# Kernel optimization log

Measured on AMD Instinct MI355X. Metric: run time of the kernel, lower is better.

Reference implementation:

```python
"""Hybrid parallel-branch decoder block (DEPTH layers, here 1).

Both token mixers read the same pre-RMSNorm input through a single combined input projection:
  branch A: multi-head latent attention (low-rank q and kv compression, decoupled rotary key),
            dense causal softmax over 128-query blocks;
  branch B: DSA sparse attention: a lightweight indexer scores every visible key, each query keeps
            top-k = min(256, L/4) admissible keys, which are gathered and attended (GQA heads,
            partial rotary on the first quarter of each head).
Each branch output is multiplied by its own SiLU gate path, projected to D_MODEL, weighted by a
per-channel sigmoid merge gate computed from the input, summed, and passed through one output
projection into the residual stream.
Inputs: x (BATCH, SEQ, D_MODEL) float32, positions (BATCH, SEQ) int32, per-layer parameters stacked
with a leading DEPTH axis. Output: (BATCH, SEQ, D_MODEL).
"""
import jax, jax.numpy as jnp
from jax import lax
import numpy as np

D_MODEL = 1024
BATCH = 4
SEQ = 4096
DEPTH = 1

MLA_HEADS = 8
MLA_Q_RANK = 256
MLA_KV_RANK = 128
MLA_NOPE_DIM = 64
MLA_ROPE_DIM = 32
MLA_QK_DIM = MLA_NOPE_DIM + MLA_ROPE_DIM
MLA_V_DIM = 64
MLA_WIDTH = MLA_HEADS * MLA_V_DIM
DSA_HEADS = 8
DSA_KV_HEADS = 2
DSA_HEAD_DIM = 64
DSA_WIDTH = DSA_HEADS * DSA_HEAD_DIM
DSA_ROT_DIM = DSA_HEAD_DIM // 4
IDX_HEADS = 8
IDX_DIM = 32
IDX_ROT_DIM = IDX_DIM // 4
INDEX_TOPK_MAX = 256
ROPE_THETA = 500000.0
Q_BLOCK = 128
NORM_EPS = 1e-6

IN_SPLITS = (
    MLA_Q_RANK, MLA_KV_RANK, MLA_ROPE_DIM, MLA_WIDTH,
    DSA_HEADS * DSA_HEAD_DIM, DSA_KV_HEADS * DSA_HEAD_DIM,
    DSA_KV_HEADS * DSA_HEAD_DIM, DSA_WIDTH,
    IDX_HEADS * IDX_DIM, IDX_DIM, IDX_HEADS,
    D_MODEL, D_MODEL,
)
D_IN = sum(IN_SPLITS)


def rms_norm(x, gain):
    xf = x.astype(jnp.float32)
    y = xf * lax.rsqrt(jnp.mean(xf * xf, axis=-1, keepdims=True) + NORM_EPS)
    return (y * gain.astype(jnp.float32)).astype(x.dtype)


def rope_angles(positions, rot_dim):
    inv_freq = ROPE_THETA ** (-jnp.arange(0, rot_dim, 2, dtype=jnp.float32) / rot_dim)
    ang = positions.astype(jnp.float32)[..., None] * inv_freq
    return jnp.cos(ang), jnp.sin(ang)


def apply_rope(x, cos, sin):
    xf = x.astype(jnp.float32)
    half = xf.shape[-1] // 2
    x1, x2 = xf[..., :half], xf[..., half:]
    c, s = cos[:, :, None, :], sin[:, :, None, :]
    return jnp.concatenate([x1 * c - x2 * s, x2 * c + x1 * s], axis=-1).astype(x.dtype)


def partial_rope(x, cos, sin, rot_dim):
    return jnp.concatenate([apply_rope(x[..., :rot_dim], cos, sin), x[..., rot_dim:]], axis=-1)


def to_blocks(a):
    b, s = a.shape[0], a.shape[1]
    a = a.reshape((b, s // Q_BLOCK, Q_BLOCK) + a.shape[2:])
    return jnp.moveaxis(a, 1, 0)


def from_blocks(a):
    a = jnp.moveaxis(a, 0, 1)
    return a.reshape((a.shape[0], a.shape[1] * a.shape[2]) + a.shape[3:])


def mla_attention(q, k, v):
    s_len = q.shape[1]
    scale = MLA_QK_DIM ** -0.5
    key_pos = jnp.arange(s_len, dtype=jnp.int32)
    starts = jnp.arange(s_len // Q_BLOCK, dtype=jnp.int32) * Q_BLOCK

    def one_block(args):
        qb, start = args
        qpos = start + jnp.arange(Q_BLOCK, dtype=jnp.int32)
        sc = jnp.einsum('bqhd,bkhd->bhqk', qb, k).astype(jnp.float32) * scale
        causal = key_pos[None, :] <= qpos[:, None]
        sc = jnp.where(causal[None, None], sc, -jnp.inf)
        p = jax.nn.softmax(sc, axis=-1).astype(v.dtype)
        return jnp.einsum('bhqk,bkhd->bqhd', p, v)

    return from_blocks(lax.map(one_block, (to_blocks(q), starts)))


def dsa_attention(q, k, v, q_idx, k_idx, w_idx, k_top):
    bsz, s_len, n_heads, hd = q.shape
    n_kv = k.shape[2]
    grp = n_heads // n_kv
    scale = hd ** -0.5
    key_pos = jnp.arange(s_len, dtype=jnp.int32)
    starts = jnp.arange(s_len // Q_BLOCK, dtype=jnp.int32) * Q_BLOCK
    gather = jax.vmap(lambda kb, ib: kb[ib])

    def one_block(args):
        qb, qib, wb, start = args
        qpos = start + jnp.arange(Q_BLOCK, dtype=jnp.int32)
        rel = jax.nn.relu(jnp.einsum('bqhd,bsd->bqhs', qib, k_idx).astype(jnp.float32))
        score = jnp.einsum('bqhs,bqh->bqs', rel, wb.astype(jnp.float32))
        causal = key_pos[None, None, :] <= qpos[None, :, None]
        score = jnp.where(causal, score, -jnp.inf)
        _, sel = lax.top_k(score, k_top)
        valid = sel <= qpos[None, :, None]
        kg = gather(k, sel)
        vg = gather(v, sel)
        qg = qb.reshape(bsz, Q_BLOCK, n_kv, grp, hd)
        sc = jnp.einsum('bqkgd,bqjkd->bqkgj', qg, kg).astype(jnp.float32) * scale
        sc = jnp.where(valid[:, :, None, None, :], sc, -jnp.inf)
        p = jax.nn.softmax(sc, axis=-1).astype(v.dtype)
        o = jnp.einsum('bqkgj,bqjkd->bqkgd', p, vg)
        return o.reshape(bsz, Q_BLOCK, n_heads, hd)

    out = lax.map(one_block, (to_blocks(q), to_blocks(q_idx), to_blocks(w_idx), starts))
    return from_blocks(out)


def setup_inputs(seed: int = 0) -> dict:
    key = jax.random.key(seed)
    ks = jax.random.split(key, 20)
    f32 = jnp.float32

    def w(k, shape, fan_in):
        return jax.random.normal(k, shape, f32) * fan_in ** -0.5

    def g(k, n):
        return 1.0 + 0.01 * jax.random.normal(k, (DEPTH, n), f32)

    x = jax.random.normal(ks[0], (BATCH, SEQ, D_MODEL), f32)
    positions = jnp.broadcast_to(jnp.arange(SEQ, dtype=jnp.int32)[None, :], (BATCH, SEQ))
    return {
        'x': x,
        'positions': positions,
        'norm_gain': g(ks[1], D_MODEL),
        'w_in': w(ks[2], (DEPTH, D_MODEL, D_IN), D_MODEL),
        'b_merge': 0.01 * jax.random.normal(ks[3], (DEPTH, 2, D_MODEL), f32),
        'mla_q_norm': g(ks[4], MLA_Q_RANK),
        'mla_w_uq': w(ks[5], (DEPTH, MLA_Q_RANK, MLA_HEADS * MLA_QK_DIM), MLA_Q_RANK),
        'mla_kv_norm': g(ks[6], MLA_KV_RANK),
        'mla_w_ukv': w(ks[7], (DEPTH, MLA_KV_RANK, MLA_HEADS * (MLA_NOPE_DIM + MLA_V_DIM)), MLA_KV_RANK),
        'mla_q_gain': g(ks[8], MLA_QK_DIM),
        'mla_k_gain': g(ks[9], MLA_QK_DIM),
        'dsa_q_gain': g(ks[10], DSA_HEAD_DIM),
        'dsa_k_gain': g(ks[11], DSA_HEAD_DIM),
        'w_branch_mla': w(ks[12], (DEPTH, MLA_WIDTH, D_MODEL), MLA_WIDTH),
        'w_branch_dsa': w(ks[13], (DEPTH, DSA_WIDTH, D_MODEL), DSA_WIDTH),
        'w_out': w(ks[14], (DEPTH, D_MODEL, D_MODEL), D_MODEL),
    }


def reference(x, positions, norm_gain, w_in, b_merge, mla_q_norm, mla_w_uq, mla_kv_norm, mla_w_ukv,
              mla_q_gain, mla_k_gain, dsa_q_gain, dsa_k_gain, w_branch_mla, w_branch_dsa, w_out):
    bsz, s_len, _ = x.shape
    k_top = min(INDEX_TOPK_MAX, s_len // 4)
    offsets = [int(o) for o in np.cumsum(IN_SPLITS)[:-1]]
    cos_m, sin_m = rope_angles(positions, MLA_ROPE_DIM)
    cos_d, sin_d = rope_angles(positions, DSA_ROT_DIM)
    cos_i, sin_i = rope_angles(positions, IDX_ROT_DIM)

    for l in range(DEPTH):
        h = rms_norm(x, norm_gain[l])
        proj = h @ w_in[l]
        (c_q, c_kv, k_pe, gate_a, q_b, k_b, v_b, gate_b,
         q_i, k_i, w_i, m_a, m_b) = jnp.split(proj, offsets, axis=-1)

        q_a = (rms_norm(c_q, mla_q_norm[l]) @ mla_w_uq[l]).reshape(bsz, s_len, MLA_HEADS, MLA_QK_DIM)
        kv_a = (rms_norm(c_kv, mla_kv_norm[l]) @ mla_w_ukv[l]).reshape(
            bsz, s_len, MLA_HEADS, MLA_NOPE_DIM + MLA_V_DIM)
        k_nope, v_a = kv_a[..., :MLA_NOPE_DIM], kv_a[..., MLA_NOPE_DIM:]
        k_rope = jnp.broadcast_to(k_pe[:, :, None, :], (bsz, s_len, MLA_HEADS, MLA_ROPE_DIM))
        k_a = jnp.concatenate([k_nope, k_rope], axis=-1)
        q_a = rms_norm(q_a, mla_q_gain[l])
        k_a = rms_norm(k_a, mla_k_gain[l])
        q_a = jnp.concatenate([q_a[..., :MLA_NOPE_DIM], apply_rope(q_a[..., MLA_NOPE_DIM:], cos_m, sin_m)], axis=-1)
        k_a = jnp.concatenate([k_a[..., :MLA_NOPE_DIM], apply_rope(k_a[..., MLA_NOPE_DIM:], cos_m, sin_m)], axis=-1)
        o_a = mla_attention(q_a, k_a, v_a).reshape(bsz, s_len, MLA_WIDTH) * jax.nn.silu(gate_a)

        q_b = rms_norm(q_b.reshape(bsz, s_len, DSA_HEADS, DSA_HEAD_DIM), dsa_q_gain[l])
        k_b = rms_norm(k_b.reshape(bsz, s_len, DSA_KV_HEADS, DSA_HEAD_DIM), dsa_k_gain[l])
        v_b = v_b.reshape(bsz, s_len, DSA_KV_HEADS, DSA_HEAD_DIM)
        q_b = partial_rope(q_b, cos_d, sin_d, DSA_ROT_DIM)
        k_b = partial_rope(k_b, cos_d, sin_d, DSA_ROT_DIM)
        q_i = partial_rope(q_i.reshape(bsz, s_len, IDX_HEADS, IDX_DIM), cos_i, sin_i, IDX_ROT_DIM)
        k_i = partial_rope(k_i[:, :, None, :], cos_i, sin_i, IDX_ROT_DIM)[:, :, 0, :]
        w_i = w_i * (IDX_HEADS ** -0.5 * IDX_DIM ** -0.5)
        o_b = dsa_attention(q_b, k_b, v_b, q_i, k_i, w_i, k_top).reshape(bsz, s_len, DSA_WIDTH)
        o_b = o_b * jax.nn.silu(gate_b)

        merged = (jax.nn.sigmoid(m_a + b_merge[l, 0]) * (o_a @ w_branch_mla[l])
                  + jax.nn.sigmoid(m_b + b_merge[l, 1]) * (o_b @ w_branch_dsa[l]))
        x = x + merged @ w_out[l]
    return x
```

## Files before the change

### kernel.hip

```cpp
#include <hip/hip_runtime.h>
#include <cstdio>

typedef unsigned short bf16_t;
typedef unsigned int u32;
typedef unsigned long long u64;

constexpr int NB = 4, SEQ = 4096, NT = NB * SEQ, DM = 1024, DIN = 4552, NP = 4608;
constexpr int C_CQ = 0, C_CKV = 256, C_KPE = 384, C_KI = 416, C_WI = 448, C_GA = 512, C_QB = 1024, C_KB = 1536, C_VB = 1664,
              C_GB = 1792, C_QI = 2304, C_MA = 2560, C_MB = 3584;
constexpr size_t MiB = 1u << 20;
constexpr size_t OFF_WIN = 0, OFF_WUQ = 9 * MiB, OFF_WUKV = 9 * MiB + 512 * 1024, OFF_WBR = 10 * MiB, OFF_WOUT = 12 * MiB,
                 OFF_ROPE = 14 * MiB, OFF_WI = 17 * MiB + 512 * 1024, OFF_H = 18 * MiB, OFF_AO = 18 * MiB, OFF_PROJ = 50 * MiB,
                 OFF_KVA = 206 * MiB, OFF_MERGED = 206 * MiB, OFF_MASK = 238 * MiB, OFF_KI = 246 * MiB;
constexpr int BAR_WORDS = 3776, BAR_DONE = 3520;
constexpr int BAR_QSEL = 3632, BAR_QATT = 3648;
constexpr int BAR_P1 = 3536, BAR_P2B = 3552, BAR_SEL = 3568;
__device__ unsigned g_bar[BAR_WORDS];
constexpr int LDS_MISC = 131072 + 512;
constexpr int LDS_XCH = 131072 + 1024;
constexpr size_t OUT_QA = 0, OUT_KA = 24 * MiB;
constexpr int LDS_BYTES = 147456;
constexpr int NTHREADS = 512;

struct Params {
    const float* x; const int* pos; const float* norm_gain; const float* w_in; const float* b_merge;
    const float* mla_q_norm; const float* w_uq; const float* mla_kv_norm; const float* w_ukv;
    const float* mla_q_gain; const float* mla_k_gain; const float* dsa_q_gain; const float* dsa_k_gain;
    const float* w_br_mla; const float* w_br_dsa; const float* w_out;
    float* out; unsigned char* ws;
};

__device__ const float c_inv_freq[28] = {
    1.000000000e+00f, 4.403665960e-01f, 1.939227432e-01f, 8.539710194e-02f, 3.760603070e-02f, 1.656044088e-02f, 7.292664610e-03f, 3.211446106e-03f,
    1.414213562e-03f, 6.227724371e-04f, 2.742481884e-04f, 1.207697351e-04f, 5.318295734e-05f, 2.341999971e-05f, 1.031338525e-05f, 4.541670478e-06f,
    1.000000000e+00f, 1.939227432e-01f, 3.760603070e-02f, 7.292664610e-03f, 1.414213562e-03f, 2.742481884e-04f, 5.318295734e-05f, 1.031338525e-05f,
    1.000000000e+00f, 3.760603070e-02f, 1.414213562e-03f, 5.318295734e-05f};

__device__ __forceinline__ void wg_signal(unsigned* ctr, unsigned inc) {
    asm volatile("s_waitcnt vmcnt(0)" ::: "memory");
    __syncthreads();
    if (threadIdx.x == 0) { __builtin_amdgcn_fence(__ATOMIC_RELEASE, "agent"); asm volatile("s_waitcnt vmcnt(0)" ::: "memory");
        __hip_atomic_fetch_add(ctr, inc, __ATOMIC_RELAXED, __HIP_MEMORY_SCOPE_AGENT); }
}
__device__ __forceinline__ void wg_wait(unsigned* ctr, unsigned target) {
    if (threadIdx.x == 0) { unsigned sp = 0u;
        while (__hip_atomic_load(ctr, __ATOMIC_RELAXED, __HIP_MEMORY_SCOPE_AGENT) < target) { __builtin_amdgcn_s_sleep(2); if (++sp > (1u << 24)) break; }
        __builtin_amdgcn_fence(__ATOMIC_ACQUIRE, "agent"); asm volatile("s_waitcnt vmcnt(0)" ::: "memory"); }
    __syncthreads();
}
__device__ __forceinline__ int wg_ticket(unsigned* ctr, unsigned limit, volatile __attribute__((address_space(3))) unsigned* slot) {
    __syncthreads();
    if (threadIdx.x == 0) *slot = __hip_atomic_fetch_add(ctr, 1u, __ATOMIC_RELAXED, __HIP_MEMORY_SCOPE_AGENT);
    __syncthreads();
    const unsigned v = (unsigned)__builtin_amdgcn_readfirstlane((int)*slot);
    return v < limit ? (int)v : -1;
}
__device__ __forceinline__ unsigned ticket_issue(unsigned* ctr) {
    unsigned tv = 0u; if (threadIdx.x == 0) tv = __hip_atomic_fetch_add(ctr, 1u, __ATOMIC_RELAXED, __HIP_MEMORY_SCOPE_AGENT);
    return tv;
}
__device__ __forceinline__ unsigned ticket_collect(unsigned tv, volatile __attribute__((address_space(3))) unsigned* slot) {
    if (threadIdx.x == 0) *slot = tv;
    __syncthreads();
    return (unsigned)__builtin_amdgcn_readfirstlane((int)*slot);
}
__device__ __forceinline__ int opaque_tid() { int t = threadIdx.x; asm volatile("" : "+v"(t)); return t; }
__device__ __forceinline__ float bf2f(bf16_t v) { return __uint_as_float(((u32)v) << 16); }
__device__ __forceinline__ bf16_t f2bf(float f) { u32 u = __float_as_uint(f); return (bf16_t)((u + 0x7fffu + ((u >> 16) & 1u)) >> 16); }
__device__ __forceinline__ float wave_sum(float v) {
#pragma unroll
    for (int o = 1; o < 64; o <<= 1) v += __shfl_xor(v, o);
    return v;
}
__device__ __forceinline__ float wave_max(float v) {
#pragma unroll
    for (int o = 1; o < 64; o <<= 1) v = fmaxf(v, __shfl_xor(v, o));
    return v;
}
__device__ __forceinline__ int oldcol(int n) {
    if (n < 416) return n;
    if (n < 448) return 2464 + (n - 416);
    if (n < 456) return 2496 + (n - 448);
    if (n < 512) return -1;
    if (n < 1024) return 416 + (n - 512);
    if (n < 1536) return 928 + (n - 1024);
    if (n < 1664) return 1440 + (n - 1536);
    if (n < 1792) return 1568 + (n - 1664);
    if (n < 2304) return 1696 + (n - 1792);
    if (n < 2560) return 2208 + (n - 2304);
    if (n < 3584) return 2504 + (n - 2560);
    return 3528 + (n - 3584);
}
__device__ __forceinline__ void sincos_d(double x, double& s, double& c) {
    const double two_over_pi = 0.63661977236758134308, pio2_hi = 1.57079632679489655800e+00, pio2_lo = 6.12323399573676603587e-17;
    const double q = rint(x * two_over_pi);
    double r = fma(-q, pio2_hi, x); r = fma(-q, pio2_lo, r);
    const double r2 = r * r;
    double sp = 1.0 / 1307674368000.0;
    sp = fma(sp, r2, -1.0 / 6227020800.0);
    sp = fma(sp, r2, 1.0 / 39916800.0);
    sp = fma(sp, r2, -1.0 / 362880.0);
    sp = fma(sp, r2, 1.0 / 5040.0);
    sp = fma(sp, r2, -1.0 / 120.0);
    sp = fma(sp, r2, 1.0 / 6.0);
    sp = fma(sp, -r2, 1.0);
    const double sr = sp * r;
    double cp = 1.0 / 20922789888000.0;
    cp = fma(cp, r2, -1.0 / 87178291200.0);
    cp = fma(cp, r2, 1.0 / 479001600.0);
    cp = fma(cp, r2, -1.0 / 3628800.0);
    cp = fma(cp, r2, 1.0 / 40320.0);
    cp = fma(cp, r2, -1.0 / 720.0);
    cp = fma(cp, r2, 1.0 / 24.0);
    cp = fma(cp, r2, -0.5);
    const double cr = fma(cp, r2, 1.0);
    const int n = ((int)q) & 3;
    s = (n == 0) ? sr : (n == 1) ? cr : (n == 2) ? -sr : -cr;
    c = (n == 0) ? cr : (n == 1) ? -sr : (n == 2) ? -cr : sr;
}

__device__ __forceinline__ void unpack8(const uint4 w, float (&f)[8]) {
    f[0] = __uint_as_float(w.x << 16); f[1] = __uint_as_float(w.x & 0xffff0000u);
    f[2] = __uint_as_float(w.y << 16); f[3] = __uint_as_float(w.y & 0xffff0000u);
    f[4] = __uint_as_float(w.z << 16); f[5] = __uint_as_float(w.z & 0xffff0000u);
    f[6] = __uint_as_float(w.w << 16); f[7] = __uint_as_float(w.w & 0xffff0000u);
}

namespace pg8 {
#define PG8_LAS __attribute__((address_space(3)))
typedef unsigned short bf16_t;
typedef short bf16x8 __attribute__((ext_vector_type(8)));
typedef float f32x4 __attribute__((ext_vector_type(4)));
typedef unsigned u32x4 __attribute__((ext_vector_type(4)));
constexpr int BM = 256, BK = 64, HALF = 128, HTB = HALF * BK * 2  , STAGE_BYTES = 8 * HTB, NXCD = 8, WGM = 8;

__host__ __device__ __forceinline__ int lds_byte(int r, int c) { const int st = (r >> 4) * 2 + (c >> 5), rr = r & 15, cc = c & 31, ob = rr * 64 + cc * 2; return st * 1024 + (ob ^ (((ob >> 9) & 1) << 5)); }
__host__ __device__ __forceinline__ void stage_rc(int b, int& R, int& C) { const int st = b / 1024, sb = b % 1024, swz = sb ^ (((sb >> 9) & 1) << 5); R = (st >> 1) * 16 + swz / 64; C = (st & 1) * 32 + (swz % 64) / 2; }
__host__ __device__ __forceinline__ int perm32(int rho) { const int n = rho >> 4, i = rho & 15; return 8 * (i >> 2) + 4 * n + (i & 3); }

struct Unit { int pm, pn; };
struct Gemm { const bf16_t* A; const bf16_t* Bt; int M, N, K, lda, ldb; };

struct StaticOrder {
    int nM, nN, nwg, G, c;
    __host__ __device__ void init(int M, int N, int G_, int c_) { nM = M / BM; nN = N / BM; nwg = nM * nN; G = G_; c = c_; }
    __host__ __device__ bool next(int i, Unit& u) const {
        const long L = (long)i * G + c; if (L >= nwg) return false;
        int wgid = (int)L; { const int q = nwg / NXCD, r = nwg % NXCD, xcd = wgid % NXCD, off = wgid / NXCD; wgid = (xcd < r ? xcd * (q + 1) : r * (q + 1) + (xcd - r) * q) + off; }
        const int nig = WGM * nN, gid = wgid / nig, fm = gid * WGM, gsz = (nM - fm) < WGM ? (nM - fm) : WGM;
        u.pm = fm + ((wgid % nig) % gsz); u.pn = (wgid % nig) / gsz; return true;
    }
    __device__ __forceinline__ void a_ready(const Unit&) const {}
    __device__ __forceinline__ void done(const Unit&) const {}
};
struct ProjOrder : StaticOrder {
    unsigned* ctr;
    __device__ __forceinline__ void done(const Unit& u) const { if (ctr && u.pn >= 8 && u.pn < 12) wg_signal(ctr, 1u); }
};
struct ListOrder {
    int nM, nN, G, c, id0, id1;
    __host__ __device__ bool next(int i, Unit& u) const {
        int L; if (G > 0) { L = i * G + c; if (L >= nM * nN) return false; } else { L = i == 0 ? id0 : (i == 1 ? id1 : -1); if (L < 0) return false; }
        u.pm = L / nN; u.pn = L % nN; return true;
    }
    __device__ __forceinline__ void a_ready(const Unit&) const {}
    __device__ __forceinline__ void done(const Unit&) const {}
};


__device__ __forceinline__ unsigned cvt_pk_bf16(float lo, float hi) { unsigned r; asm volatile("v_cvt_pk_bf16_f32 %0, %1, %2" : "=v"(r) : "v"(lo), "v"(hi)); return r; }
struct EpiBf16 {
    static constexpr bool PERM = true, AFTER_DRAIN = false, MID = false;
    bf16_t* O; int ldc;
    __device__ __forceinline__ void operator()(const f32x4 (&acc)[2][2][4][2], const Unit& u, int wr, int wc, int fr, int fq) const {
        const int row0 = u.pm * BM + wr * 64 + fr, col0 = u.pn * BM + wc * 32 + 8 * fq;
#pragma unroll
        for (int ai = 0; ai < 2; ++ai)
#pragma unroll
            for (int m = 0; m < 4; ++m) { bf16_t* rowp = O + (size_t)(row0 + ai * HALF + m * 16) * ldc + col0;
#pragma unroll
                for (int bj = 0; bj < 2; ++bj) { const f32x4 v0 = acc[ai][bj][m][0], v1 = acc[ai][bj][m][1];
                    u32x4 w; w.x = cvt_pk_bf16(v0[0], v0[1]); w.y = cvt_pk_bf16(v0[2], v0[3]); w.z = cvt_pk_bf16(v1[0], v1[1]); w.w = cvt_pk_bf16(v1[2], v1[3]);
                    *(u32x4*)(rowp + bj * HALF) = w; } }
    }
};
struct EpiProj {
    static constexpr bool PERM = true, AFTER_DRAIN = false, MID = false;
    bf16_t* proj; bf16_t* kic; float* wi; const float* rope; const float* gq; const float* gkv; const float* gkb; PG8_LAS float* xch;
    __device__ __forceinline__ static void st8v(bf16_t* p, const f32x4 a, const f32x4 b) {
        u32x4 w; w.x = cvt_pk_bf16(a[0], a[1]); w.y = cvt_pk_bf16(a[2], a[3]); w.z = cvt_pk_bf16(b[0], b[1]); w.w = cvt_pk_bf16(b[2], b[3]); *(u32x4*)p = w; }
    __device__ __forceinline__ void operator()(const f32x4 (&acc)[2][2][4][2], const Unit& u, int wr, int wc, int fr, int fq) const {
        const int pn = u.pn; const int rowb = u.pm * BM + wr * 64 + fr;
        const bool normt = (pn == 0) | (pn == 1) | (pn == 6);
        if (normt) {
#pragma unroll
            for (int ai = 0; ai < 2; ++ai)
#pragma unroll
                for (int m = 0; m < 4; ++m) {
                    float s = 0.f;
#pragma unroll
                    for (int n = 0; n < 2; ++n)
#pragma unroll
                        for (int j = 0; j < 4; ++j) { s = __builtin_fmaf(acc[ai][0][m][n][j], acc[ai][0][m][n][j], s); if (pn == 0) s = __builtin_fmaf(acc[ai][1][m][n][j], acc[ai][1][m][n][j], s); }
                    s += __shfl_xor(s, 16); s += __shfl_xor(s, 32);
                    if (fq == 0) xch[(ai * HALF + wr * 64 + m * 16 + fr) * 4 + wc] = s;
                }
            asm volatile("s_waitcnt lgkmcnt(0)" ::: "memory"); __builtin_amdgcn_s_barrier(); asm volatile("" ::: "memory");
        }
#pragma unroll
        for (int ai = 0; ai < 2; ++ai)
#pragma unroll
            for (int m = 0; m < 4; ++m) {
                const int rl = ai * HALF + wr * 64 + m * 16 + fr; const size_t row = (size_t)(rowb + ai * HALF + m * 16);
                bf16_t* prow = proj + row * NP; const float* cs = rope + row * 56;
                f32x4 a0 = acc[ai][0][m][0], a1 = acc[ai][0][m][1], b0 = acc[ai][1][m][0], b1 = acc[ai][1][m][1];
                const int c = wc * 32 + 8 * fq;
                if (pn == 0) {
                    const f32x4 pp = *(const PG8_LAS f32x4*)(xch + rl * 4); const float r = rsqrtf(((pp[0] + pp[1]) + (pp[2] + pp[3])) * (1.f / 256.f) + 1e-6f);
                    const f32x4 g0 = *(const f32x4*)(gq + c), g1 = *(const f32x4*)(gq + c + 4), g2 = *(const f32x4*)(gq + 128 + c), g3 = *(const f32x4*)(gq + 128 + c + 4);
                    st8v(prow + C_CQ + c, a0 * r * g0, a1 * r * g1); st8v(prow + C_CQ + 128 + c, b0 * r * g2, b1 * r * g3);
                } else if (pn == 1) {
                    const f32x4 pp = *(const PG8_LAS f32x4*)(xch + rl * 4); const float r = rsqrtf(((pp[0] + pp[1]) + (pp[2] + pp[3])) * (1.f / 128.f) + 1e-6f);
                    const f32x4 g0 = *(const f32x4*)(gkv + c), g1 = *(const f32x4*)(gkv + c + 4);
                    st8v(prow + C_CKV + c, a0 * r * g0, a1 * r * g1);
                    if (wc == 0) st8v(prow + C_KPE + 8 * fq, b0, b1);
                    else if (wc == 1) {
                        if (fq == 0) { const f32x4 c0 = *(const f32x4*)(cs + 48), c1 = *(const f32x4*)(cs + 52);
                            const f32x4 x1 = b0, x2 = b1;
                            b0[0] = x1[0] * c0[0] - x2[0] * c0[1]; b1[0] = x2[0] * c0[0] + x1[0] * c0[1]; b0[1] = x1[1] * c0[2] - x2[1] * c0[3]; b1[1] = x2[1] * c0[2] + x1[1] * c0[3];
                            b0[2] = x1[2] * c1[0] - x2[2] * c1[1]; b1[2] = x2[2] * c1[0] + x1[2] * c1[1]; b0[3] = x1[3] * c1[2] - x2[3] * c1[3]; b1[3] = x2[3] * c1[2] + x1[3] * c1[3]; }
                        st8v(kic + row * 32 + 8 * fq, b0, b1);
                    } else if (wc == 2 && fq == 0) { *(f32x4*)(wi + row * 8) = b0 * 0.0625f; *(f32x4*)(wi + row * 8 + 4) = b1 * 0.0625f; }
                } else if (pn == 6) {
                    const f32x4 pp = *(const PG8_LAS f32x4*)(xch + rl * 4); const float tot = (wc & 2) ? (pp[2] + pp[3]) : (pp[0] + pp[1]); const float r = rsqrtf(tot * (1.f / 64.f) + 1e-6f);
                    const int d = (wc & 1) * 32 + 8 * fq;
                    const f32x4 g0 = *(const f32x4*)(gkb + d), g1 = *(const f32x4*)(gkb + d + 4);
                    a0 = a0 * r * g0; a1 = a1 * r * g1;
                    {
                        f32x4 p0, p1;
#pragma unroll
                        for (int j = 0; j < 4; ++j) { p0[j] = __shfl_xor(a0[j], 16); p1[j] = __shfl_xor(a1[j], 16); }
                        if ((wc & 1) == 0 && fq < 2) {
                            const f32x4 c0 = *(const f32x4*)(cs + 32), c1 = *(const f32x4*)(cs + 36), c2 = *(const f32x4*)(cs + 40), c3 = *(const f32x4*)(cs + 44);
                            const float sg = fq == 0 ? -1.f : 1.f;
                            a0[0] = a0[0] * c0[0] + sg * p0[0] * c0[1]; a0[1] = a0[1] * c0[2] + sg * p0[1] * c0[3]; a0[2] = a0[2] * c1[0] + sg * p0[2] * c1[1]; a0[3] = a0[3] * c1[2] + sg * p0[3] * c1[3];
                            a1[0] = a1[0] * c2[0] + sg * p1[0] * c2[1]; a1[1] = a1[1] * c2[2] + sg * p1[1] * c2[3]; a1[2] = a1[2] * c3[0] + sg * p1[2] * c3[1]; a1[3] = a1[3] * c3[2] + sg * p1[3] * c3[3];
                        }
                    }
                    st8v(prow + C_KB + (wc >> 1) * 64 + d, a0, a1);
                    st8v(prow + C_VB + c, b0, b1);
                } else if (pn == 9) {
                    if (fq == 0) { const f32x4 c0 = *(const f32x4*)(cs + 48), c1 = *(const f32x4*)(cs + 52);
#pragma unroll
                        for (int hb = 0; hb < 2; ++hb) { f32x4& x1r = hb ? b0 : a0; f32x4& x2r = hb ? b1 : a1; const f32x4 x1 = x1r, x2 = x2r;
                            x1r[0] = x1[0] * c0[0] - x2[0] * c0[1]; x2r[0] = x2[0] * c0[0] + x1[0] * c0[1]; x1r[1] = x1[1] * c0[2] - x2[1] * c0[3]; x2r[1] = x2[1] * c0[2] + x1[1] * c0[3];
                            x1r[2] = x1[2] * c1[0] - x2[2] * c1[1]; x2r[2] = x2[2] * c1[0] + x1[2] * c1[1]; x1r[3] = x1[3] * c1[2] - x2[3] * c1[3]; x2r[3] = x2[3] * c1[2] + x1[3] * c1[3]; } }
                    st8v(prow + C_QI + c, a0, a1); st8v(prow + C_QI + 128 + c, b0, b1);
                } else {
                    st8v(prow + pn * 256 + c, a0, a1); st8v(prow + pn * 256 + 128 + c, b0, b1);
                }
            }
    }
};
struct EpiKV {
    static constexpr bool PERM = true, AFTER_DRAIN = false, MID = false;
    bf16_t* ka; bf16_t* kva; const bf16_t* proj; const float* rope; const float* gk; PG8_LAS float* xch;
    __device__ __forceinline__ void operator()(const f32x4 (&acc)[2][2][4][2], const Unit& u, int wr, int wc, int fr, int fq) const {
        const int pn = u.pn; const int rowb = u.pm * BM + wr * 64 + fr;
#pragma unroll
        for (int ai = 0; ai < 2; ++ai)
#pragma unroll
            for (int m = 0; m < 4; ++m) {
                const int rl = ai * HALF + wr * 64 + m * 16 + fr; const size_t row = (size_t)(rowb + ai * HALF + m * 16);
                if (wc < 2) {
#pragma unroll
                    for (int bj = 0; bj < 2; ++bj) { float s = 0.f;
#pragma unroll
                        for (int n = 0; n < 2; ++n)
#pragma unroll
                            for (int j = 0; j < 4; ++j) s = __builtin_fmaf(acc[ai][bj][m][n][j], acc[ai][bj][m][n][j], s);
                        s += __shfl_xor(s, 16); s += __shfl_xor(s, 32);
                        if (fq == 0) xch[(rl * 2 + bj) * 4 + wc] = s; }
                } else if (wc == 2) {
                    const u32x4 w = *(const u32x4*)(proj + row * NP + C_KPE + 8 * fq);
                    const f32x4 q0 = (f32x4){__uint_as_float(w.x << 16), __uint_as_float(w.x & 0xffff0000u), __uint_as_float(w.y << 16), __uint_as_float(w.y & 0xffff0000u)};
                    const f32x4 q1 = (f32x4){__uint_as_float(w.z << 16), __uint_as_float(w.z & 0xffff0000u), __uint_as_float(w.w << 16), __uint_as_float(w.w & 0xffff0000u)};
                    float s = 0.f;
#pragma unroll
                    for (int j = 0; j < 4; ++j) { s = __builtin_fmaf(q0[j], q0[j], s); s = __builtin_fmaf(q1[j], q1[j], s); }
                    s += __shfl_xor(s, 16); s += __shfl_xor(s, 32);
                    if (fq == 0) { xch[(rl * 2 + 0) * 4 + 2] = s; xch[(rl * 2 + 1) * 4 + 2] = s; }
                }
            }
        asm volatile("s_waitcnt lgkmcnt(0)" ::: "memory"); __builtin_amdgcn_s_barrier(); asm volatile("" ::: "memory");
#pragma unroll
        for (int ai = 0; ai < 2; ++ai)
#pragma unroll
            for (int m = 0; m < 4; ++m) {
                const int rl = ai * HALF + wr * 64 + m * 16 + fr; const size_t row = (size_t)(rowb + ai * HALF + m * 16);
                f32x4 pe0 = {0.f, 0.f, 0.f, 0.f}, pe1 = {0.f, 0.f, 0.f, 0.f};
                if (wc == 2) {
                    const u32x4 w = *(const u32x4*)(proj + row * NP + C_KPE + 8 * fq);
                    pe0 = (f32x4){__uint_as_float(w.x << 16), __uint_as_float(w.x & 0xffff0000u), __uint_as_float(w.y << 16), __uint_as_float(w.y & 0xffff0000u)};
                    pe1 = (f32x4){__uint_as_float(w.z << 16), __uint_as_float(w.z & 0xffff0000u), __uint_as_float(w.w << 16), __uint_as_float(w.w & 0xffff0000u)};
                }
#pragma unroll
                for (int bj = 0; bj < 2; ++bj) {
                    const int h = 2 * pn + bj;
                    const f32x4 a0 = acc[ai][bj][m][0], a1 = acc[ai][bj][m][1];
                    if (wc >= 2) EpiProj::st8v(kva + row * 1024 + h * 128 + 64 + (wc - 2) * 32 + 8 * fq, a0, a1);
                    if (wc <= 2) {
                        const f32x4 pp = *(const PG8_LAS f32x4*)(xch + (rl * 2 + bj) * 4); const float r = rsqrtf((pp[0] + pp[1] + pp[2]) * (1.f / 96.f) + 1e-6f);
                        if (wc < 2) { const int d = wc * 32 + 8 * fq; const f32x4 g0 = *(const f32x4*)(gk + d), g1 = *(const f32x4*)(gk + d + 4);
                            EpiProj::st8v(ka + row * 768 + h * 96 + d, a0 * r * g0, a1 * r * g1);
                        } else {
                            const int d = 64 + 8 * fq; const f32x4 g0 = *(const f32x4*)(gk + d), g1 = *(const f32x4*)(gk + d + 4);
                            f32x4 y0 = pe0 * r * g0, y1 = pe1 * r * g1, p0, p1;
#pragma unroll
                            for (int j = 0; j < 4; ++j) { p0[j] = __shfl_xor(y0[j], 32); p1[j] = __shfl_xor(y1[j], 32); }
                            const float* cs = rope + row * 56 + (fq & 1) * 16;
                            const f32x4 c0 = *(const f32x4*)(cs), c1 = *(const f32x4*)(cs + 4), c2 = *(const f32x4*)(cs + 8), c3 = *(const f32x4*)(cs + 12);
                            const float sg = fq < 2 ? -1.f : 1.f;
                            y0[0] = y0[0] * c0[0] + sg * p0[0] * c0[1]; y0[1] = y0[1] * c0[2] + sg * p0[1] * c0[3]; y0[2] = y0[2] * c1[0] + sg * p0[2] * c1[1]; y0[3] = y0[3] * c1[2] + sg * p0[3] * c1[3];
                            y1[0] = y1[0] * c2[0] + sg * p1[0] * c2[1]; y1[1] = y1[1] * c2[2] + sg * p1[1] * c2[3]; y1[2] = y1[2] * c3[0] + sg * p1[2] * c3[1]; y1[3] = y1[3] * c3[2] + sg * p1[3] * c3[3];
                            EpiProj::st8v(ka + row * 768 + h * 96 + d, y0, y1);
                        }
                    }
                }
            }
    }
};
__device__ __forceinline__ float expneg_c(float v) { return __expf(-__builtin_fminf(__builtin_fmaxf(v, -80.f), 80.f)); }
struct EpiGate2 {
    static constexpr bool PERM = true, AFTER_DRAIN = false, MID = true;
    bf16_t* O; const bf16_t* proj; const float* bias;
    __device__ __forceinline__ void mid(f32x4 (&acc)[2][2][4][2], const Unit& u, int wr, int wc, int fr, int fq) const {
        int row0 = u.pm * BM + wr * 64 + fr, col0 = u.pn * BM + wc * 32 + 8 * fq;
        asm volatile("" : "+v"(row0), "+v"(col0));
#pragma unroll
        for (int bj = 0; bj < 2; ++bj) { const int col = col0 + bj * HALF;
            f32x4 ba[2], bb[2];
#pragma unroll
            for (int n = 0; n < 2; ++n) { ba[n] = *(const f32x4*)(bias + col + 4 * n); bb[n] = *(const f32x4*)(bias + 1024 + col + 4 * n); }
#pragma unroll
            for (int ai = 0; ai < 2; ++ai) {
                u32x4 wa[4], wb[4];
#pragma unroll
                for (int m = 0; m < 4; ++m) { const size_t row = (size_t)(row0 + ai * HALF + m * 16); wa[m] = *(const u32x4*)(proj + row * NP + C_MA + col); wb[m] = *(const u32x4*)(proj + row * NP + C_MB + col); }
#pragma unroll
                for (int m = 0; m < 4; ++m) {
#pragma unroll
                    for (int e = 0; e < 4; ++e) {
                        const float ea0 = expneg_c(__uint_as_float(wa[m][e] << 16) + ba[e >> 1][(2 * e) & 3]), ea1 = expneg_c(__uint_as_float(wa[m][e] & 0xffff0000u) + ba[e >> 1][(2 * e + 1) & 3]);
                        const float eb0 = expneg_c(__uint_as_float(wb[m][e] << 16) + bb[e >> 1][(2 * e) & 3]), eb1 = expneg_c(__uint_as_float(wb[m][e] & 0xffff0000u) + bb[e >> 1][(2 * e + 1) & 3]);
                        acc[ai][bj][m][e >> 1][(2 * e) & 3] *= (1.f + eb0) * __builtin_amdgcn_rcpf(1.f + ea0);
                        acc[ai][bj][m][e >> 1][(2 * e + 1) & 3] *= (1.f + eb1) * __builtin_amdgcn_rcpf(1.f + ea1);
                    } }
                asm volatile("" ::: "memory"); }
        }
    }
    __device__ __forceinline__ void operator()(const f32x4 (&acc)[2][2][4][2], const Unit& u, int wr, int wc, int fr, int fq) const {
        const int row0 = u.pm * BM + wr * 64 + fr, col0 = u.pn * BM + wc * 32 + 8 * fq;
#pragma unroll
        for (int bj = 0; bj < 2; ++bj) { const int col = col0 + bj * HALF;
            f32x4 bb[2];
#pragma unroll
            for (int n = 0; n < 2; ++n) bb[n] = *(const f32x4*)(bias + 1024 + col + 4 * n);
            u32x4 wbq[8];
#pragma unroll
            for (int q = 0; q < 8; ++q) { const size_t row = (size_t)(row0 + (q >> 2) * HALF + (q & 3) * 16); wbq[q] = *(const u32x4*)(proj + row * NP + C_MB + col); }
#pragma unroll
            for (int q = 0; q < 8; ++q) { const size_t row = (size_t)(row0 + (q >> 2) * HALF + (q & 3) * 16); const u32x4 wb = wbq[q]; u32x4 w;
#pragma unroll
                    for (int e = 0; e < 4; ++e) {
                        const float g0 = __builtin_amdgcn_rcpf(1.f + expneg_c(__uint_as_float(wb[e] << 16) + bb[e >> 1][(2 * e) & 3])), g1 = __builtin_amdgcn_rcpf(1.f + expneg_c(__uint_as_float(wb[e] & 0xffff0000u) + bb[e >> 1][(2 * e + 1) & 3]));
                        w[e] = cvt_pk_bf16(acc[q >> 2][bj][q & 3][e >> 1][(2 * e) & 3] * g0, acc[q >> 2][bj][q & 3][e >> 1][(2 * e + 1) & 3] * g1);
                    }
                    *(u32x4*)(O + row * 1024 + col) = w; }
        }
    }
};
struct EpiResid {
    static constexpr bool PERM = true, AFTER_DRAIN = false, MID = false;
    float* out; const float* x;
    __device__ __forceinline__ void operator()(const f32x4 (&acc)[2][2][4][2], const Unit& u, int wr, int wc, int fr, int fq) const {
        const int row0 = u.pm * BM + wr * 64 + fr, col0 = u.pn * BM + wc * 32 + 8 * fq;
#pragma unroll
        for (int ai = 0; ai < 2; ++ai)
#pragma unroll
            for (int m = 0; m < 4; ++m) { const size_t row = (size_t)(row0 + ai * HALF + m * 16);
#pragma unroll
                for (int bj = 0; bj < 2; ++bj) { const size_t o = row * 1024 + col0 + bj * HALF;
                    *(f32x4*)(out + o) = *(const f32x4*)(x + o) + acc[ai][bj][m][0];
                    *(f32x4*)(out + o + 4) = *(const f32x4*)(x + o + 4) + acc[ai][bj][m][1]; } }
    }
};

template <class Epi, class Sched, bool ALIGN_EPI = false, bool SP2 = false>
__device__ __forceinline__ void gemm_phase(PG8_LAS unsigned char* lds, const Gemm g, const Sched& S, const Epi& E) {
    const int tid = opaque_tid(), wid = __builtin_amdgcn_readfirstlane(tid >> 6), lane = tid & 63, wr = wid >> 2, wc = wid & 3, fr = lane & 15, fq = lane >> 4;
    int K = g.K; asm volatile("" : "+s"(K));
    const int nt = K / BK;
    unsigned voffA[2], voffB[2];
#pragma unroll
    for (int i = 0; i < 2; ++i) { int R, C; stage_rc(tid * 16 + i * 8192, R, C); const int Rb = Epi::PERM ? ((R & ~31) + perm32(R & 31)) : R;
        voffA[i] = (unsigned)(R * g.lda + C) * 2u; voffB[i] = (unsigned)(Rb * g.ldb + C) * 2u; }
    const size_t kstep = (size_t)(BK * 2);
    const size_t hstepA = (size_t)HALF * g.lda * 2, hstepB = (size_t)HALF * g.ldb * 2;
    const size_t tstepA = 2 * hstepA, tstepB = 2 * hstepB;
    const unsigned ldsw = (unsigned)wid * 1024u;
    const int aoff = lds_byte(wr * 64 + fr, fq * 8), boff = lds_byte(wc * 32 + fr, fq * 8);
#define PG8_SA(b, h) (((b) * 2 + (h)) * HTB)
#define PG8_SB(b, h) ((4 + (b) * 2 + (h)) * HTB)
#define PG8_STAGE(bufoff, gbase, voff) do { _Pragma("unroll") for (int _i = 0; _i < 2; ++_i) \
        __builtin_amdgcn_global_load_lds((const unsigned*)((const char*)(gbase) + (voff)[_i]), (PG8_LAS unsigned*)(lds + (bufoff) + ldsw + _i * 8192), 16, 0, 0); } while (0)
#define PG8_LDA(dst, b, h) do { _Pragma("unroll") for (int m = 0; m < 4; ++m) _Pragma("unroll") for (int k = 0; k < 2; ++k) dst[m][k] = *(const PG8_LAS bf16x8*)(lds + PG8_SA(b, h) + aoff + m * 2048 + k * 1024); } while (0)
#define PG8_LDB(dst, b, h) do { _Pragma("unroll") for (int n = 0; n < 2; ++n) _Pragma("unroll") for (int k = 0; k < 2; ++k) dst[n][k] = *(const PG8_LAS bf16x8*)(lds + PG8_SB(b, h) + boff + n * 2048 + k * 1024); } while (0)
#define PG8_MMA(ai, bj, At, Bt) do { __builtin_amdgcn_s_setprio(1); _Pragma("unroll") for (int m = 0; m < 4; ++m) _Pragma("unroll") for (int n = 0; n < 2; ++n) _Pragma("unroll") for (int k = 0; k < 2; ++k) \
        acc[ai][bj][m][n] = __builtin_amdgcn_mfma_f32_16x16x32_bf16(Bt[n][k], At[m][k], acc[ai][bj][m][n], 0, 0, 0); __builtin_amdgcn_s_setprio(0); } while (0)
#define PG8_WAIT_V(n) asm volatile("s_waitcnt vmcnt(" #n ")" ::: "memory")
#define PG8_WAIT_L(n) asm volatile("s_waitcnt lgkmcnt(" #n ")" ::: "memory")
#define PG8_BAR __builtin_amdgcn_s_barrier()
#define PG8_SCHED __builtin_amdgcn_sched_barrier(0)
    Unit cur, nxt; int ui = 0;
    if (!S.next(0, cur)) return;
    f32x4 acc[2][2][4][2];
#pragma unroll
    for (int a = 0; a < 2; ++a)
#pragma unroll
        for (int b = 0; b < 2; ++b)
#pragma unroll
            for (int m = 0; m < 4; ++m)
#pragma unroll
                for (int n = 0; n < 2; ++n) acc[a][b][m][n] = (f32x4){0.f, 0.f, 0.f, 0.f};
    bf16x8 At[4][2], B0[2][2], B1[2][2];
    const char* cA = (const char*)g.A + (size_t)cur.pm * tstepA; const char* cB = (const char*)g.Bt + (size_t)cur.pn * tstepB;
    S.a_ready(cur);
    if constexpr (SP2) {
        PG8_STAGE(PG8_SB(0, 0), cB, voffB); PG8_STAGE(PG8_SB(0, 1), cB + hstepB, voffB); PG8_STAGE(PG8_SA(0, 0), cA, voffA); PG8_STAGE(PG8_SA(0, 1), cA + hstepA, voffA);
        if (wr == 1) PG8_BAR;
        PG8_WAIT_V(2); PG8_BAR;
        PG8_STAGE(PG8_SB(1, 0), cB + kstep, voffB); PG8_STAGE(PG8_SA(1, 0), cA + kstep, voffA); PG8_STAGE(PG8_SB(1, 1), cB + hstepB + kstep, voffB);
        PG8_WAIT_V(6); PG8_BAR;
    } else {
        PG8_STAGE(PG8_SB(0, 0), cB, voffB); PG8_STAGE(PG8_SA(0, 0), cA, voffA); PG8_STAGE(PG8_SB(0, 1), cB + hstepB, voffB); PG8_STAGE(PG8_SA(0, 1), cA + hstepA, voffA);
        if (wr == 1) PG8_BAR;
        PG8_WAIT_V(4); PG8_BAR;
        PG8_STAGE(PG8_SB(1, 0), cB + kstep, voffB); PG8_STAGE(PG8_SA(1, 0), cA + kstep, voffA); PG8_STAGE(PG8_SB(1, 1), cB + hstepB + kstep, voffB);
        PG8_WAIT_V(6); PG8_BAR;
    }
    for (;;) {
        const bool has_next = S.next(ui + 1, nxt);
        const char* nA = has_next ? (const char*)g.A + (size_t)nxt.pm * tstepA : cA; const char* nB = has_next ? (const char*)g.Bt + (size_t)nxt.pn * tstepB : cB;
        for (int t = 0; t < nt; t += 2) {
            if constexpr (Epi::MID) { if (t == (nt >> 1)) E.mid(acc, cur, wr, wc, fr, fq); }
            const bool last = (t == nt - 2);
            const char* a1 = cA + (size_t)(t + 1) * kstep;
            const char* a2 = last ? nA : cA + (size_t)(t + 2) * kstep; const char* b2 = last ? nB : cB + (size_t)(t + 2) * kstep;
            const char* a3 = a2 + kstep; const char* b3 = b2 + kstep;
            if (last && has_next) S.a_ready(nxt);
            if constexpr (SP2) {
            PG8_LDB(B0, 0, 0); PG8_LDB(B1, 0, 1); PG8_SCHED; PG8_LDA(At, 0, 0); PG8_STAGE(PG8_SA(1, 1), a1 + hstepA, voffA);
            PG8_WAIT_V(8); PG8_WAIT_L(0); PG8_BAR; PG8_MMA(0, 0, At, B0); PG8_MMA(0, 1, At, B1); PG8_BAR; PG8_SCHED;
            PG8_LDA(At, 0, 1); PG8_STAGE(PG8_SB(0, 0), b2, voffB); PG8_STAGE(PG8_SB(0, 1), b2 + hstepB, voffB); PG8_STAGE(PG8_SA(0, 0), a2, voffA);
            PG8_WAIT_V(8); PG8_WAIT_L(0); PG8_BAR; PG8_MMA(1, 0, At, B0); PG8_MMA(1, 1, At, B1); PG8_BAR; PG8_SCHED;
            PG8_LDB(B0, 1, 0); PG8_LDB(B1, 1, 1); PG8_SCHED; PG8_LDA(At, 1, 0); PG8_STAGE(PG8_SA(0, 1), a2 + hstepA, voffA);
            PG8_WAIT_V(8); PG8_WAIT_L(0); PG8_BAR; PG8_MMA(0, 0, At, B0); PG8_MMA(0, 1, At, B1); PG8_BAR; PG8_SCHED;
            PG8_LDA(At, 1, 1); PG8_STAGE(PG8_SB(1, 0), b3, voffB); PG8_STAGE(PG8_SB(1, 1), b3 + hstepB, voffB); PG8_STAGE(PG8_SA(1, 0), a3, voffA);
            PG8_WAIT_V(8); PG8_WAIT_L(0); PG8_BAR; PG8_MMA(1, 0, At, B0); PG8_MMA(1, 1, At, B1); PG8_BAR; PG8_SCHED;
            } else {
            PG8_LDB(B0, 0, 0); PG8_SCHED; PG8_LDA(At, 0, 0); PG8_STAGE(PG8_SA(1, 1), a1 + hstepA, voffA);
            PG8_WAIT_L(8); PG8_BAR; PG8_WAIT_L(0); PG8_MMA(0, 0, At, B0); PG8_BAR; PG8_SCHED;
            PG8_LDB(B1, 0, 1); PG8_STAGE(PG8_SB(0, 0), b2, voffB);
            PG8_BAR; PG8_WAIT_L(0); PG8_MMA(0, 1, At, B1); PG8_BAR;
            PG8_LDA(At, 0, 1); PG8_STAGE(PG8_SA(0, 0), a2, voffA);
            PG8_BAR; PG8_WAIT_L(0); PG8_MMA(1, 0, At, B0); PG8_BAR; PG8_SCHED;
            PG8_STAGE(PG8_SB(0, 1), b2 + hstepB, voffB);
            PG8_WAIT_V(6); PG8_BAR; PG8_MMA(1, 1, At, B1); PG8_BAR;
            PG8_LDB(B0, 1, 0); PG8_SCHED; PG8_LDA(At, 1, 0); PG8_STAGE(PG8_SA(0, 1), a2 + hstepA, voffA);
            PG8_WAIT_L(8); PG8_BAR; PG8_WAIT_L(0); PG8_MMA(0, 0, At, B0); PG8_BAR; PG8_SCHED;
            PG8_LDB(B1, 1, 1); PG8_STAGE(PG8_SB(1, 0), b3, voffB);
            PG8_BAR; PG8_WAIT_L(0); PG8_MMA(0, 1, At, B1); PG8_BAR;
            PG8_LDA(At, 1, 1); PG8_STAGE(PG8_SA(1, 0), a3, voffA);
            PG8_BAR; PG8_WAIT_L(0); PG8_MMA(1, 0, At, B0); PG8_BAR; PG8_SCHED;
            PG8_STAGE(PG8_SB(1, 1), b3 + hstepB, voffB);
            PG8_WAIT_V(6); PG8_BAR; PG8_MMA(1, 1, At, B1); PG8_BAR;
            }
        }
        if constexpr (ALIGN_EPI) { if (wr == 0) PG8_BAR; }
        if constexpr (!Epi::AFTER_DRAIN) { E(acc, cur, wr, wc, fr, fq); S.done(cur); }
        if (!has_next) break;
#pragma unroll
        for (int a = 0; a < 2; ++a)
#pragma unroll
            for (int b = 0; b < 2; ++b)
#pragma unroll
                for (int m = 0; m < 4; ++m)
#pragma unroll
                    for (int n = 0; n < 2; ++n) acc[a][b][m][n] = (f32x4){0.f, 0.f, 0.f, 0.f};
        cur = nxt; cA = nA; cB = nB; ++ui;
        if constexpr (ALIGN_EPI) { if (wr == 1) PG8_BAR; }
    }
    PG8_WAIT_V(0);
    if constexpr (!ALIGN_EPI) { if (wr == 0) PG8_BAR; }
    PG8_BAR;
    if constexpr (Epi::AFTER_DRAIN) { E.fused(acc, cur, wr, wc, fr, fq, lds, wid, lane); S.done(cur); }
#undef PG8_SA
#undef PG8_SB
#undef PG8_STAGE
#undef PG8_LDA
#undef PG8_LDB
#undef PG8_MMA
#undef PG8_WAIT_V
#undef PG8_WAIT_L
#undef PG8_BAR
#undef PG8_SCHED
}
}

namespace att {
typedef short bf16x8 __attribute__((ext_vector_type(8)));
typedef short s16x4 __attribute__((ext_vector_type(4)));
typedef float f32x16 __attribute__((ext_vector_type(16)));
typedef unsigned u32x4 __attribute__((ext_vector_type(4)));
typedef float f32x2_t __attribute__((ext_vector_type(2))); typedef __bf16 bf16x2_t __attribute__((ext_vector_type(2)));
typedef __attribute__((address_space(3))) const char* lds_cptr;
typedef short v4i16_t __attribute__((ext_vector_type(4)));
#define ASBAR() __builtin_amdgcn_sched_barrier(0)
#define APIN(x) asm volatile("" : "+v"(x))
#define AMFMA(a, b, c) __builtin_amdgcn_mfma_f32_32x32x16_bf16(a, b, c, 0, 0, 0)
#define AWAIT_BAR(N) asm volatile("s_waitcnt vmcnt(" #N ") lgkmcnt(0)\n\ts_barrier" ::: "memory")
#define AMX3(a, b, c) __builtin_fmaxf(__builtin_fmaxf((a), (b)), (c))
__device__ __forceinline__ int crow(int r, int hi) { return (r & 3) + 8 * (r >> 2) + 4 * hi; }
__device__ __forceinline__ void glds16(const void* gsrc, unsigned lds_dst) { unsigned keep;
    asm volatile("s_mov_b32 %0, m0\n\ts_mov_b32 m0, %2\n\ts_nop 0\n\tglobal_load_lds_dwordx4 %1, off\n\ts_mov_b32 m0, %0" : "=&s"(keep) : "v"(gsrc), "s"(lds_dst) : "memory"); }
__device__ __forceinline__ unsigned cvtpk_s(float lo, float hi) { f32x2_t v = {lo, hi}; bf16x2_t b = __builtin_convertvector(v, bf16x2_t); return __builtin_bit_cast(unsigned, b); }
__device__ __forceinline__ void kload2(bf16x8* kf, lds_cptr kp, int j) { kf[2 * j] = *(const __attribute__((address_space(3))) bf16x8*)(kp + j * 2048); kf[2 * j + 1] = *(const __attribute__((address_space(3))) bf16x8*)(kp + j * 2048 + 512); }
__device__ __forceinline__ bf16x8 kfrag(lds_cptr kp, int f) { return *(const __attribute__((address_space(3))) bf16x8*)(kp + (f >> 1) * 2048 + (f & 1) * 512); }
__device__ __forceinline__ s16x4 vtr(lds_cptr p) { return __builtin_bit_cast(s16x4, __builtin_amdgcn_ds_read_tr16_b64_v4i16((__attribute__((address_space(3))) v4i16_t*)p)); }
__device__ __forceinline__ void wait_bar_n(int n) {
    if (n <= 0) AWAIT_BAR(0); else if (n == 1) AWAIT_BAR(1); else if (n == 2) AWAIT_BAR(2); else if (n == 3) AWAIT_BAR(3); else if (n == 4) AWAIT_BAR(4); else AWAIT_BAR(5);
}
__device__ __forceinline__ void cmask(f32x16& p0, f32x16& p1, int jb, int qrel, int hi) {
    const int kb = 64 * jb + 4 * hi;
#pragma unroll
    for (int r = 0; r < 16; ++r) { const int kv = kb + (r & 3) + 8 * (r >> 2); if (kv > qrel) p0[r] = -INFINITY; if (kv + 32 > qrel) p1[r] = -INFINITY; } }
__device__ __forceinline__ float silu_f(float g) { return g / (1.f + __expf(-g)); }

template <int DQK> struct Geo {
    static constexpr int ND0 = DQK / 16, NKF = 2 * ND0, KSLOT = (DQK / 8) * 1024, VSLOT = 8192;
    static constexpr int LDS_K = 0, LDS_V = 4 * KSLOT, LDS_WS = LDS_V + 3 * VSLOT, LDS_OST = LDS_WS + 2048, LDS_BYTES = LDS_OST + 8 * 4096;
};
typedef const __attribute__((address_space(4))) u64* cu64p;
#define exp2_msel2(A, B, MA, MB) do { float a_ = (A), b_ = (B); \
    asm("v_exp_f32 %0, %0\n\tv_exp_f32 %1, %1\n\tv_cndmask_b32 %0, 0, %0, %2\n\tv_cndmask_b32 %1, 0, %1, %3" : "+v"(a_), "+v"(b_) : "s"(MA), "s"(MB)); (A) = a_; (B) = b_; } while (0)
template <int DQK, int PQ, int PK, int PV, int PO, int PG, int MODE, class NextQ>
__device__ __forceinline__ void attn_unit(const int qb, const bf16_t* Qb, const bf16_t* Kb, const bf16_t* Vb, bf16_t* Ob, const bf16_t* Gb, char* shm, const u64* Mb, const float* rope_b, const float* qgain,
                                          bf16x8 (&qpre)[6], const bool use_pre, NextQ& nq) {
    typedef Geo<DQK> G;
    constexpr int ND0 = G::ND0, KSLOT = G::KSLOT, VSLOT = G::VSLOT, LDS_K = G::LDS_K, LDS_V = G::LDS_V, LDS_WS = G::LDS_WS, LDS_OST = G::LDS_OST;
    constexpr float THRL = 8.f;
    int tid = threadIdx.x; asm volatile("" : "+v"(tid));
    const int lane = tid & 63, r32 = lane & 31, hi = lane >> 5; const int wid = __builtin_amdgcn_readfirstlane(tid >> 6);
    const int q0 = qb * 256, NT = (q0 + 256) / 64;
    const bf16_t* Qw = Qb + (long)(q0 + wid * 32) * PQ;
    const unsigned lds0 = (unsigned)(uintptr_t)shm;
    float* wsf = (float*)(shm + LDS_WS) + wid * 64;
    const int nkp = (DQK == 96 && wid < 4) ? 2 : 1;
    const bf16_t* ksrc = Kb + (long)lane * PK + wid * 8;
    const bf16_t* vsrc = Vb + (long)(16 * (wid & 3) + (lane >> 2)) * PV + (wid >> 2) * 32 + (lane & 3) * 8;
    const unsigned kdst = lds0 + LDS_K + wid * 1024, vdst = lds0 + LDS_V + wid * 1024;
#define DMA_K(t, sl) do { glds16(ksrc + (long)(t) * 64 * PK, (unsigned)__builtin_amdgcn_readfirstlane(kdst + (sl) * KSLOT)); \
        if (nkp == 2) glds16(ksrc + (long)(t) * 64 * PK + 64, (unsigned)__builtin_amdgcn_readfirstlane(kdst + (sl) * KSLOT + 8192)); } while (0)
#define DMA_V(t, sl) glds16(vsrc + (long)(t) * 64 * PV, (unsigned)__builtin_amdgcn_readfirstlane(vdst + (sl) * VSLOT))
    const lds_cptr shm3 = (lds_cptr)shm;
    const lds_cptr kp0 = shm3 + LDS_K + hi * 1024 + r32 * 16;
    const lds_cptr vp0 = shm3 + LDS_V + ((lane >> 4) & 1) * 32 + (lane & 3) * 8 + (4 * hi + ((lane & 15) >> 2)) * 64;
    DMA_K(0, 0); DMA_V(0, 0); DMA_K(1, 1);
    bf16x8 qr[ND0];
#pragma unroll
    for (int d0 = 0; d0 < ND0; ++d0) qr[d0] = use_pre ? qpre[d0] : *reinterpret_cast<const bf16x8*>(&Qw[(long)r32 * PQ + d0 * 16 + hi * 8]);
    {
        float v[ND0][8]; float ss = 0.f;
#pragma unroll
        for (int d0 = 0; d0 < ND0; ++d0)
#pragma unroll
            for (int e = 0; e < 8; ++e) { v[d0][e] = __uint_as_float(((unsigned)(unsigned short)qr[d0][e]) << 16); ss = __builtin_fmaf(v[d0][e], v[d0][e], ss); }
        ss += __shfl_xor(ss, 32);
        const float rn = rsqrtf(ss * (1.f / DQK) + 1e-6f);
        constexpr float QS = (DQK == 96) ? 0.14724445f : 0.18033688f;
#pragma unroll
        for (int d0 = 0; d0 < ND0; ++d0)
#pragma unroll
            for (int e = 0; e < 8; ++e) v[d0][e] = v[d0][e] * rn * qgain[16 * d0 + 8 * hi + e] * QS;
        const float* cs = rope_b + (size_t)(q0 + wid * 32 + r32) * 56;
        if (DQK == 96) {
            float4 c4[4];
#pragma unroll
            for (int i = 0; i < 4; ++i) c4[i] = *(const float4*)(cs + hi * 16 + 4 * i);
            const float cc[8] = {c4[0].x, c4[0].z, c4[1].x, c4[1].z, c4[2].x, c4[2].z, c4[3].x, c4[3].z}, sn[8] = {c4[0].y, c4[0].w, c4[1].y, c4[1].w, c4[2].y, c4[2].w, c4[3].y, c4[3].w};
#pragma unroll
            for (int e = 0; e < 8; ++e) { const float a = v[ND0 - 2][e], bb = v[ND0 - 1][e]; v[ND0 - 2][e] = a * cc[e] - bb * sn[e]; v[ND0 - 1][e] = bb * cc[e] + a * sn[e]; }
        } else {
            float4 c4[4];
#pragma unroll
            for (int i = 0; i < 4; ++i) c4[i] = *(const float4*)(cs + 32 + 4 * i);
            const float cc[8] = {c4[0].x, c4[0].z, c4[1].x, c4[1].z, c4[2].x, c4[2].z, c4[3].x, c4[3].z}, sn[8] = {c4[0].y, c4[0].w, c4[1].y, c4[1].w, c4[2].y, c4[2].w, c4[3].y, c4[3].w};
#pragma unroll
            for (int e = 0; e < 8; ++e) { const float pr = __shfl_xor(v[0][e], 32); v[0][e] = hi == 0 ? v[0][e] * cc[e] - pr * sn[e] : v[0][e] * cc[e] + pr * sn[e]; }
        }
#pragma unroll
        for (int d0 = 0; d0 < ND0; ++d0)
#pragma unroll
            for (int e = 0; e < 8; e += 2) { const unsigned pk = cvtpk_s(v[d0][e], v[d0][e + 1]); qr[d0][e] = (short)(pk & 0xffffu); qr[d0][e + 1] = (short)(pk >> 16); }
    }
    float mhat = 0.f, l_reg = 0.f; f32x16 o[2], negm;
    { float z = 0.f; asm volatile("" : "+v"(z));
#pragma unroll
      for (int r = 0; r < 16; ++r) { o[0][r] = z; o[1][r] = z; negm[r] = z; } asm volatile("" : "+v"(negm)); }
    const int qrel = wid * 32 + r32; bool resc = false;
    const cu64p mwave = (cu64p)(uintptr_t)(Mb + (size_t)(qb * 8 + wid) * 16);
#define MLOAD(m0, m1, t) do { if (MODE == 1) { const cu64p mp_ = mwave + (size_t)(2 * (t)) * 2048; \
        _Pragma("unroll") for (int r = 0; r < 16; ++r) { m0[r] = mp_[r]; m1[r] = mp_[2048 + r]; } } } while (0)
    f32x16 pA0, pA1, pB0, pB1; bf16x8 kf[2 * ND0]; s16x4 vlo[8], vhi[8]; u32x4 pw[4];
    int sl_prev = 0, sl_cur = 0, sl_next = 1;
#define ROT() do { sl_prev = sl_cur; sl_cur = sl_next; sl_next = (sl_next == 2) ? 0 : sl_next + 1; } while (0)
#define RESC() do { if (resc) { asm volatile("s_waitcnt lgkmcnt(0)" ::: "memory"); \
        _Pragma("unroll") for (int d_ = 0; d_ < 2; ++d_) _Pragma("unroll") for (int r = 0; r < 16; ++r) o[d_][r] *= wsf[crow(r, hi)]; } } while (0)
#define CMASKT(C0, C1, t) do { if (MODE == 0) { const int jb_ = (t) - (NT - 4); if (jb_ >= 0) cmask(C0, C1, jb_, qrel, hi); } } while (0)
#define DECIDE(C0, C1) do { float a_ = AMX3(C0[0], C0[1], C1[0]), b_ = AMX3(C0[2], C0[3], C1[1]); a_ = AMX3(a_, C1[2], C1[3]); \
        _Pragma("unroll") for (int r = 4; r < 16; r += 4) { a_ = AMX3(a_, C0[r], C0[r + 1]); b_ = AMX3(b_, C0[r + 2], C0[r + 3]); a_ = AMX3(a_, C1[r], C1[r + 1]); b_ = AMX3(b_, C1[r + 2], C1[r + 3]); } \
        float rm_ = __builtin_fmaxf(a_, b_); { auto rr_ = __builtin_amdgcn_permlane32_swap(__float_as_uint(rm_), __float_as_uint(rm_), false, false); rm_ = __builtin_fmaxf(__uint_as_float(rr_[0]), __uint_as_float(rr_[1])); } \
        resc = false; \
        if (__builtin_expect(__any(rm_ > THRL), 0)) { const float dl_ = __builtin_fmaxf(rm_, 0.f); mhat += dl_; \
            _Pragma("unroll") for (int r = 0; r < 16; ++r) { C0[r] -= dl_; C1[r] -= dl_; } \
            _Pragma("unroll") for (int r = 0; r < 16; ++r) negm[r] = -mhat; asm volatile("" : "+v"(negm)); \
            const float f_ = __builtin_amdgcn_exp2f(-dl_); l_reg *= f_; if (hi == 0) wsf[r32] = f_; resc = true; } } while (0)
    DMA_K(2, 2);
    wait_bar_n(1 + 2 * nkp);
    {
        const lds_cptr kb = kp0;
#pragma unroll
        for (int d0 = 0; d0 < ND0; ++d0) {
            const bf16x8 b0 = *(const __attribute__((address_space(3))) bf16x8*)(kb + d0 * 2048);
            const bf16x8 b1 = *(const __attribute__((address_space(3))) bf16x8*)(kb + d0 * 2048 + 512);
            if (d0 == 0) { pA0 = AMFMA(b0, qr[0], negm); pA1 = AMFMA(b1, qr[0], negm); }
            else { pA0 = AMFMA(b0, qr[d0], pA0); pA1 = AMFMA(b1, qr[d0], pA1); }
        }
    }
    CMASKT(pA0, pA1, 0);
    DECIDE(pA0, pA1);
    if (MODE == 1) { u64 m0[16], m1[16]; MLOAD(m0, m1, 0);
#pragma unroll
        for (int r = 0; r < 16; r += 2) { exp2_msel2(pA0[r], pA0[r + 1], m0[r], m0[r + 1]); exp2_msel2(pA1[r], pA1[r + 1], m1[r], m1[r + 1]); } }
    else {
#pragma unroll
        for (int r = 0; r < 16; ++r) { pA0[r] = __builtin_amdgcn_exp2f(pA0[r]); pA1[r] = __builtin_amdgcn_exp2f(pA1[r]); } }
    wait_bar_n(0);
    RESC();
    DMA_K(3, 3); DMA_V(1, 1);
    ROT();
#pragma unroll
    for (int f = 0; f < 4; ++f) kf[f] = kfrag(kp0 + 1 * KSLOT, f);
#define PELM(P0, P1, i) (((i) < 16) ? P0[(i) & 15] : P1[(i) & 15])
#define VFR(i) (bf16x8){vlo[i][0], vlo[i][1], vlo[i][2], vlo[i][3], vhi[i][0], vhi[i][1], vhi[i][2], vhi[i][3]}
#define VRD(i) do { vlo[i] = vtr(vp_ + (((i) >> 2) * 4096 + ((i) & 3) * 1024)); vhi[i] = vtr(vp_ + (((i) >> 2) * 4096 + ((i) & 3) * 1024 + 512)); } while (0)
#define STEP(C0, C1, P0, P1, t, GK, GV, GL) do { ASBAR(); \
        const lds_cptr vp_ = vp0 + sl_prev * VSLOT; const lds_cptr kpc_ = kp0 + ((t) & 3) * KSLOT; const lds_cptr kpn_ = kp0 + (((t) + 1) & 3) * KSLOT; \
        float sacc = P0[0] + P0[1]; u64 m0_[16], m1_[16]; MLOAD(m0_, m1_, t); \
        _Pragma("unroll") for (int g = 0; g < 2 * ND0; ++g) { \
            if (g < 8) { VRD(((g) >> 1) + 4 * ((g) & 1)); } \
            if (g + 4 < 2 * ND0) { kf[g + 4] = kfrag(kpc_, g + 4); } \
            ASBAR(); \
            if ((g & 1) == 0) { C0 = AMFMA(kf[g], qr[g >> 1], (g < 2) ? negm : C0); } else { C1 = AMFMA(kf[g], qr[g >> 1], (g < 2) ? negm : C1); } \
            if (g < 8) { sacc += PELM(P0, P1, 4 * g + 2); sacc += PELM(P0, P1, 4 * g + 3); if (g < 7) { sacc += PELM(P0, P1, 4 * g + 4); sacc += PELM(P0, P1, 4 * g + 5); } APIN(sacc); \
                pw[g >> 1][2 * (g & 1)] = cvtpk_s(PELM(P0, P1, 4 * g), PELM(P0, P1, 4 * g + 1)); pw[g >> 1][2 * (g & 1) + 1] = cvtpk_s(PELM(P0, P1, 4 * g + 2), PELM(P0, P1, 4 * g + 3)); APIN(pw[g >> 1]); } \
            ASBAR(); } \
        l_reg += sacc; \
        if (GK) { DMA_K((t) + 3, ((t) + 3) & 3); } if (GV) { DMA_V((t) + 1, sl_next); } \
        CMASKT(C0, C1, t); \
        DECIDE(C0, C1); \
        ASBAR(); \
        _Pragma("unroll") for (int i = 0; i < 8; ++i) { \
            if ((GL) && i >= 4) { kf[i - 4] = kfrag(kpn_, i - 4); ASBAR(); } \
            o[i & 1] = AMFMA(__builtin_bit_cast(bf16x8, pw[i >> 1]), VFR((i >> 1) + 4 * (i & 1)), o[i & 1]); \
            if (MODE == 1) { if (i < 4) { exp2_msel2(C0[4 * i], C0[4 * i + 1], m0_[4 * i], m0_[4 * i + 1]); exp2_msel2(C0[4 * i + 2], C0[4 * i + 3], m0_[4 * i + 2], m0_[4 * i + 3]); APIN(C0); } \
                             else { exp2_msel2(C1[4 * i - 16], C1[4 * i - 15], m1_[4 * i - 16], m1_[4 * i - 15]); exp2_msel2(C1[4 * i - 14], C1[4 * i - 13], m1_[4 * i - 14], m1_[4 * i - 13]); APIN(C1); } } \
            else if (i < 4) { _Pragma("unroll") for (int e = 0; e < 4; ++e) { C0[4 * i + e] = __builtin_amdgcn_exp2f(C0[4 * i + e]); } APIN(C0); } \
            else { _Pragma("unroll") for (int e = 0; e < 4; ++e) { C1[4 * i - 16 + e] = __builtin_amdgcn_exp2f(C1[4 * i - 16 + e]); } APIN(C1); } \
            ASBAR(); } \
    } while (0)
#define ENDW(tt) do { if ((tt) + 3 < NT) wait_bar_n(nkp + 1); else if ((tt) + 2 < NT) wait_bar_n(1); else wait_bar_n(0); } while (0)
    int t = 1;
    for (; t + 5 < NT; t += 2) {
        STEP(pB0, pB1, pA0, pA1, t, true, true, true);     wait_bar_n(nkp + 1); RESC(); ROT();
        STEP(pA0, pA1, pB0, pB1, t + 1, true, true, true); wait_bar_n(nkp + 1); RESC(); ROT();
    }
    for (; t + 1 < NT; t += 2) {
        STEP(pB0, pB1, pA0, pA1, t, (t + 3 < NT), (t + 1 < NT), (t + 1 < NT));       ENDW(t);     RESC(); ROT();
        STEP(pA0, pA1, pB0, pB1, t + 1, (t + 4 < NT), (t + 2 < NT), (t + 2 < NT));   ENDW(t + 1); RESC(); ROT();
    }
    nq.issue();
    STEP(pB0, pB1, pA0, pA1, NT - 1, false, false, false); RESC();
    const bf16_t* qnext; int pqn, nd0n; nq.draw(qnext, pqn, nd0n);
    if (qnext) { const bf16_t* qn_ = qnext + (long)(wid * 32 + r32) * pqn + hi * 8;
#pragma unroll
        for (int d0 = 0; d0 < 6; ++d0) if (d0 < nd0n) qpre[d0] = *reinterpret_cast<const bf16x8*>(qn_ + d0 * 16); }
    u32x4 gq[4];
    { const bf16_t* Gw_ = Gb + (long)(q0 + wid * 32) * PG;
#pragma unroll
      for (int i = 0; i < 4; ++i) gq[i] = *(const u32x4*)(Gw_ + (long)(i * 8 + (lane >> 3)) * PG + (lane & 7) * 8); }
    {
        float sacc = pB0[0] + pB0[1];
#pragma unroll
        for (int r = 2; r < 16; ++r) sacc += pB0[r];
#pragma unroll
        for (int r = 0; r < 16; ++r) sacc += pB1[r];
        l_reg += sacc;
#pragma unroll
        for (int g = 0; g < 8; ++g) { pw[g >> 1][2 * (g & 1)] = cvtpk_s(PELM(pB0, pB1, 4 * g), PELM(pB0, pB1, 4 * g + 1)); pw[g >> 1][2 * (g & 1) + 1] = cvtpk_s(PELM(pB0, pB1, 4 * g + 2), PELM(pB0, pB1, 4 * g + 3)); }
        const lds_cptr vp_ = vp0 + sl_cur * VSLOT;
#pragma unroll
        for (int i = 0; i < 8; ++i) VRD(i);
#pragma unroll
        for (int i = 0; i < 8; ++i) o[i & 1] = AMFMA(__builtin_bit_cast(bf16x8, pw[i >> 1]), VFR((i >> 1) + 4 * (i & 1)), o[i & 1]);
    }
    { auto rr = __builtin_amdgcn_permlane32_swap(__float_as_uint(l_reg), __float_as_uint(l_reg), false, false); l_reg = __uint_as_float(rr[0]) + __uint_as_float(rr[1]); }
    if (hi == 0) wsf[32 + r32] = l_reg; asm volatile("s_waitcnt lgkmcnt(0)" ::: "memory");
    float rli[16];
#pragma unroll
    for (int r = 0; r < 16; ++r) rli[r] = __builtin_amdgcn_rcpf(wsf[32 + crow(r, hi)]);
    {
        bf16_t* stg = (bf16_t*)(shm + LDS_OST) + wid * 2048;
#pragma unroll
        for (int r = 0; r < 16; ++r) { const int orow = crow(r, hi);
#pragma unroll
            for (int d0 = 0; d0 < 2; ++d0) stg[orow * 64 + d0 * 32 + r32] = f2bf(o[d0][r] * rli[r]); }
        asm volatile("s_waitcnt lgkmcnt(0)" ::: "memory");
        bf16_t* Ow = Ob + (long)(q0 + wid * 32) * PO;
#pragma unroll
        for (int i = 0; i < 4; ++i) { const int row = i * 8 + (lane >> 3), ch = lane & 7;
            const u32x4 v = *(const u32x4*)(stg + row * 64 + ch * 8); const u32x4 g = gq[i]; u32x4 w;
#pragma unroll
            for (int e = 0; e < 4; ++e) { const float lo = __uint_as_float(v[e] << 16) * silu_f(__uint_as_float(g[e] << 16)), hh = __uint_as_float(v[e] & 0xffff0000u) * silu_f(__uint_as_float(g[e] & 0xffff0000u)); w[e] = cvtpk_s(lo, hh); }
            *(u32x4*)(Ow + (long)row * PO + ch * 8) = w; }
    }
    asm volatile("s_waitcnt lgkmcnt(0)\n\ts_barrier" ::: "memory");
#undef MLOAD
#undef DMA_K
#undef DMA_V
#undef ROT
#undef RESC
#undef CMASKT
#undef DECIDE
#undef PELM
#undef VFR
#undef VRD
#undef STEP
#undef ENDW
}
}

namespace sel {
typedef short bf16x8 __attribute__((ext_vector_type(8)));
typedef float f32x16 __attribute__((ext_vector_type(16)));
constexpr int CAP = 64;
constexpr int L_HIST = 0, L_CS = 65536, L_CI = 73728, L_MASK = 81920, L_STAT = 98304, L_SEG = 100352, L_B = 102400, L_QUOTA = 102528, L_ABOVE = 102656, L_TLO = 102784, L_THI = 102912,
              L_CC = 103040, L_FAIL = 103168  , L_QI = 103424  , L_W = 104448  , L_BYTES = 104480;
__device__ __forceinline__ int crow(int r, int hi) { return (r & 3) + 8 * (r >> 2) + 4 * hi; }
__device__ __forceinline__ void score_tile_k(f32x16& sc, const bf16x8 (&qf)[8][2], const float (&w)[8], const bf16x8 k0, const bf16x8 k1) {
#pragma unroll
    for (int r = 0; r < 16; ++r) sc[r] = 0.f;
#pragma unroll
    for (int hh = 0; hh < 8; hh += 4) {
        f32x16 x[4];
#pragma unroll
        for (int h = 0; h < 4; ++h) { x[h] = __builtin_amdgcn_mfma_f32_32x32x16_bf16(k0, qf[hh + h][0], (f32x16){}, 0, 0, 0); x[h] = __builtin_amdgcn_mfma_f32_32x32x16_bf16(k1, qf[hh + h][1], x[h], 0, 0, 0); }
#pragma unroll
        for (int h = 0; h < 4; ++h)
#pragma unroll
            for (int r = 0; r < 16; ++r) { const float xv = x[h][r]; const int xi = __float_as_int(xv); sc[r] = __builtin_fmaf(w[hh + h], __int_as_float(xi > 0 ? xi : 0), sc[r]); }
        __builtin_amdgcn_sched_barrier(0);
    }
}
__device__ __forceinline__ void score_tile(f32x16& sc, const bf16x8 (&qf)[8][2], const float (&w)[8], const bf16_t* kig, int r32, int hi) {
    const bf16x8 k0 = *(const bf16x8*)(kig + r32 * 32 + hi * 8), k1 = *(const bf16x8*)(kig + r32 * 32 + 16 + hi * 8);
    score_tile_k(sc, qf, w, k0, k1);
}
#define SEL_GLOOP_BEGIN() { const bf16_t* kp_ = kib + (size_t)wid * 1024 + r32 * 32 + hi * 8; bf16x8 kn0_ = *(const bf16x8*)kp_, kn1_ = *(const bf16x8*)(kp_ + 16); \
    for (int g = wid; g <= qblk; g += 8) { const bf16x8 kc0_ = kn0_, kc1_ = kn1_; kp_ += 8 * 1024; if (g + 8 <= qblk) { kn0_ = *(const bf16x8*)kp_; kn1_ = *(const bf16x8*)(kp_ + 16); } \
        score_tile_k(sc, qf, w, kc0_, kc1_);
#define SEL_GLOOP_END() } }
__device__ __forceinline__ int key18_of(float s, float iw, float c0) { const float f = __builtin_amdgcn_fmed3f(__builtin_fmaf(s, iw, c0), 0.f, 262143.f); return (int)f; }
__device__ __forceinline__ int bin10_of(float s, float iw1, float c1) { const float f = __builtin_amdgcn_fmed3f(__builtin_fmaf(s, iw1, c1), 0.f, 1023.99609375f); return (int)f; }
__device__ __forceinline__ void scan_top(const unsigned short* h16, int nseg, int* seg_s, const int* cum0_s, int* B_out, int* above_out, int* cnt_out, int tid) {
    { const int q = tid & 31, seg = tid >> 5; if (seg < nseg) { int s = 0;
#pragma unroll 8
        for (int i = 0; i < 64; ++i) s += h16[((seg * 64 + i) * 32) + q];
        seg_s[q * 16 + seg] = s; } }
    __syncthreads();
    if (tid < 32) {
        int cum = cum0_s ? cum0_s[tid] : 0;
        int cseg[16];
#pragma unroll
        for (int i = 0; i < 16; ++i) cseg[i] = (i < nseg) ? seg_s[tid * 16 + i] : 0;
        int sg = 0; bool found = false;
#pragma unroll
        for (int i = 15; i >= 1; --i) { if (i < nseg) { const bool hit = !found && (cum + cseg[i] >= 256); if (hit) { sg = i; found = true; } if (!found) cum += cseg[i]; } }
        int bb = -1, cb = 0; bool fb = false;
#pragma unroll 1
        for (int ch = 3; ch >= 0; --ch) {
            int cv[16];
#pragma unroll
            for (int i = 0; i < 16; ++i) cv[i] = h16[(sg * 64 + ch * 16 + i) * 32 + tid];
#pragma unroll
            for (int i = 15; i >= 0; --i) { const bool hit = !fb && (cum + cv[i] >= 256); if (hit) { bb = sg * 64 + ch * 16 + i; cb = cv[i]; fb = true; } if (!fb) cum += cv[i]; }
        }
        B_out[tid] = bb; above_out[tid] = cum; cnt_out[tid] = cb;
    }
    __syncthreads();
}

__device__ __forceinline__ unsigned sel_unit(const int b, const int qblk, const bf16_t* proj, const bf16_t* ki, const float* wi, u64* M64, unsigned char* smem, unsigned* qctr, volatile __attribute__((address_space(3))) unsigned* slot) {
    unsigned* hist = (unsigned*)(smem + L_HIST); float* cs = (float*)(smem + L_CS); int* ci = (int*)(smem + L_CI); u64* mask = (u64*)(smem + L_MASK); unsigned* mask32 = (unsigned*)(smem + L_MASK);
    float* stat = (float*)(smem + L_STAT); int* seg_s = (int*)(smem + L_SEG); int* B_s = (int*)(smem + L_B); int* quota_s = (int*)(smem + L_QUOTA); int* above_s = (int*)(smem + L_ABOVE);
    int* tlo_s = (int*)(smem + L_TLO); int* thi_s = (int*)(smem + L_THI); unsigned* cc = (unsigned*)(smem + L_CC); int* flag_s = (int*)(smem + L_FAIL); int* failq = (int*)(smem + L_FAIL + 16);
    int* cnt_s = (int*)(smem + L_STAT);
    int tid = threadIdx.x; asm volatile("" : "+v"(tid));
    const int lane = tid & 63, r32 = lane & 31, hi = lane >> 5; const int wid = __builtin_amdgcn_readfirstlane(tid >> 6);
    const size_t trow = (size_t)b * SEQ + qblk * 32 + r32;
    const bf16_t* kib = ki + (size_t)b * SEQ * 32;
    const int gend = (qblk | 7) + 1;
    const bool topk = qblk >= 8;
    for (int i = tid; i < gend * 32; i += NTHREADS) mask32[i] = 0u;
    unsigned zz = 0u; asm volatile("" : "+v"(zz));
    if (topk) for (int i = tid; i < 4096; i += NTHREADS) ((uint4*)hist)[i] = make_uint4(zz, zz, zz, zz);
    if (tid < 32) { cc[tid] = 0u; failq[tid] = 0; }
    if (tid < 4) flag_s[tid] = 0;
    bf16x8 qf[8][2]; float w[8];
#pragma unroll
    for (int h = 0; h < 8; ++h) { qf[h][0] = *(const bf16x8*)(proj + trow * NP + C_QI + h * 32 + hi * 8); qf[h][1] = *(const bf16x8*)(proj + trow * NP + C_QI + h * 32 + 16 + hi * 8); w[h] = wi[trow * 8 + h]; }
    float iw = 0.f, c0 = 0.f; int Tlo = 0x7fffffff, Thi = -1;
    f32x16 sc;
    const unsigned hadd = (r32 & 1) ? 0x10000u : 1u; const unsigned hoff = (unsigned)(r32 >> 1) * 4u;
    if (topk) {
        score_tile(sc, qf, w, kib + (size_t)wid * 32 * 32, r32, hi);
        float s1 = 0.f, s2 = 0.f;
#pragma unroll
        for (int r = 0; r < 16; ++r) { s1 += sc[r]; s2 = __builtin_fmaf(sc[r], sc[r], s2); }
        s1 += __shfl_xor(s1, 32); s2 += __shfl_xor(s2, 32);
        if (hi == 0) { stat[(wid * 32 + r32) * 2] = s1; stat[(wid * 32 + r32) * 2 + 1] = s2; }
        __syncthreads();
        { float a1 = 0.f, a2 = 0.f;
#pragma unroll
          for (int ww = 0; ww < 8; ++ww) { a1 += stat[(ww * 32 + r32) * 2]; a2 += stat[(ww * 32 + r32) * 2 + 1]; }
          const float mu = a1 * (1.f / 256.f); float var = a2 * (1.f / 256.f) - mu * mu; var = __builtin_fmaxf(var, 0.f);
          const float sd = __builtin_sqrtf(var); const float lo = mu - 6.f * sd; iw = sd > 0.f ? 262144.f / (12.f * sd) : 0.f; c0 = -lo * iw; }
        const float iw1 = iw * (1.f / 256.f), c1 = c0 * (1.f / 256.f);
        SEL_GLOOP_BEGIN()
            if (g == qblk) {
#pragma unroll
                for (int r = 0; r < 16; ++r) { const int bin = bin10_of(sc[r], iw1, c1); if (crow(r, hi) <= r32) atomicAdd((unsigned*)((unsigned char*)hist + (bin << 6) + hoff), hadd); }
            } else {
#pragma unroll
                for (int r = 0; r < 16; ++r) { const int bin = bin10_of(sc[r], iw1, c1); atomicAdd((unsigned*)((unsigned char*)hist + (bin << 6) + hoff), hadd); }
            }
        SEL_GLOOP_END()
        __syncthreads();
        scan_top((const unsigned short*)hist, 16, seg_s, nullptr, B_s, above_s, cnt_s, tid);
        if (tid < 32) {
            const int Bf = B_s[tid];
            quota_s[tid] = 256 - above_s[tid]; tlo_s[tid] = Bf * 256; thi_s[tid] = Bf * 256 + 255;
            if (Bf <= 0 || Bf >= 1023) { failq[tid] = 1; flag_s[1] = 1; }
            else if (cnt_s[tid] > CAP) flag_s[0] = 1;
        }
        __syncthreads();
        if (flag_s[0] != 0) {
            const int Bq = B_s[r32];
            __syncthreads();
            for (int i = tid; i < 1024; i += NTHREADS) ((uint4*)hist)[i] = make_uint4(zz, zz, zz, zz);
            __syncthreads();
            SEL_GLOOP_BEGIN()
                const bool diag = (g == qblk);
#pragma unroll
                for (int r = 0; r < 16; ++r) {
                    const bool valid = !diag || (crow(r, hi) <= r32);
                    const int k18 = key18_of(sc[r], iw, c0); const int sub = k18 & 255;
                    if (valid && (k18 >> 8) == Bq) atomicAdd((unsigned*)((unsigned char*)hist + (sub << 6) + hoff), hadd);
                }
            SEL_GLOOP_END()
            __syncthreads();
            scan_top((const unsigned short*)hist, 4, seg_s, above_s, tlo_s  , quota_s  , cnt_s, tid);
            if (tid < 32 && failq[tid] == 0) {
                const int B2 = tlo_s[tid], ab = quota_s[tid];
                if (B2 < 0 || cnt_s[tid] > CAP) { failq[tid] = 1; flag_s[1] = 1; }
                quota_s[tid] = 256 - ab; tlo_s[tid] = B_s[tid] * 256 + B2; thi_s[tid] = B_s[tid] * 256 + B2;
            }
            __syncthreads();
        }
        Tlo = tlo_s[r32]; Thi = thi_s[r32];
        if (failq[r32] != 0) { Tlo = 0x7fffffff; Thi = 0x7fffffff; }
    } else { __syncthreads(); }
    const unsigned twid = (unsigned)(Thi - Tlo);
#define SEL_P2_BODY(VALID) do { \
        _Pragma("unroll") for (int r = 0; r < 16; ++r) { \
            const int k16 = topk ? key18_of(sc[r], iw, c0) : 0; \
            const u64 m = __ballot((VALID) && k16 > Thi); \
            if (lane == r) mine = m; \
            if ((VALID) && (unsigned)(k16 - Tlo) <= twid) { const unsigned slot = atomicAdd(&cc[r32], 1u); if (slot < (unsigned)CAP) { cs[r32 * CAP + slot] = sc[r]; ci[r32 * CAP + slot] = g * 32 + crow(r, hi); } } \
        } } while (0)
    SEL_GLOOP_BEGIN()
        u64 mine = 0ull;
        if (g == qblk) SEL_P2_BODY(crow(r, hi) <= r32); else SEL_P2_BODY(true);
        if (lane < 16) mask[g * 16 + lane] = mine;
    SEL_GLOOP_END()
#undef SEL_P2_BODY
    __syncthreads();
    if (topk) {
        for (int qq = 0; qq < 4; ++qq) {
            const int q = wid * 4 + qq; int c = (int)cc[q]; c = c < CAP ? c : CAP; const int quo = quota_s[q];
            const float si = lane < c ? cs[q * CAP + lane] : 0.f; const int ii = lane < c ? ci[q * CAP + lane] : 0; int rank = 0;
            for (int j = 0; j < c; ++j) { const float sj = cs[q * CAP + j]; const int ij = ci[q * CAP + j]; rank += (sj > si || (sj == si && ij < ii)) ? 1 : 0; }
            if (lane < c && rank < quo) { const int g = ii >> 5, ko = ii & 31, r = (ko & 3) + 4 * (ko >> 3), hh = (ko >> 2) & 1; atomicOr(&mask32[(g * 16 + r) * 2 + hh], 1u << q); }
        }
        if (flag_s[1] != 0) {
            u64* keys = (u64*)smem; float* qi_s = (float*)(smem + L_QI); float* w_s = (float*)(smem + L_W);
            for (int qq = 0; qq < 32; ++qq) {
                if (failq[qq] == 0) continue;
                const size_t t = (size_t)b * SEQ + qblk * 32 + qq; const int n = qblk * 32 + qq + 1;
                __syncthreads();
                if (tid < 256) qi_s[tid] = bf2f(proj[t * NP + C_QI + tid]);
                if (tid < 8) w_s[tid] = wi[t * 8 + tid];
                __syncthreads();
                int Npad = 512; while (Npad < n) Npad <<= 1;
                for (int s = tid; s < Npad; s += NTHREADS) {
                    u64 key = 0;
                    if (s < n) {
                        const bf16_t* kr = kib + (size_t)s * 32; float kv[32];
#pragma unroll
                        for (int d = 0; d < 32; d += 8) { float f[8]; unpack8(*(const uint4*)(kr + d), f);
#pragma unroll
                            for (int i = 0; i < 8; ++i) kv[d + i] = f[i]; }
                        float scv = 0.f;
#pragma unroll
                        for (int h = 0; h < 8; ++h) { float d = 0.f;
#pragma unroll
                            for (int i = 0; i < 32; ++i) d = fmaf(qi_s[h * 32 + i], kv[i], d);
                            scv = fmaf(w_s[h], fmaxf(d, 0.f), scv); }
                        u32 ub = __float_as_uint(scv); ub = (ub & 0x80000000u) ? ~ub : (ub | 0x80000000u);
                        key = ((u64)ub << 32) | (u64)(0xFFFFFFFFu - (u32)s);
                    }
                    keys[s] = key;
                }
                __syncthreads();
                for (int kk = 2; kk <= Npad; kk <<= 1)
                    for (int j = kk >> 1; j > 0; j >>= 1) {
                        for (int i = tid; i < Npad; i += NTHREADS) {
                            const int ixj = i ^ j;
                            if (ixj > i) { const u64 a = keys[i], c = keys[ixj]; const bool desc = (i & kk) == 0; if (desc ? (a < c) : (a > c)) { keys[i] = c; keys[ixj] = a; } }
                        }
                        __syncthreads();
                    }
                if (tid < 256) { const int ii = (int)(0xFFFFFFFFu - (u32)(keys[tid] & 0xFFFFFFFFull)); const int g = ii >> 5, ko = ii & 31, r = (ko & 3) + 4 * (ko >> 3), hh = (ko >> 2) & 1; atomicOr(&mask32[(g * 16 + r) * 2 + hh], 1u << qq); }
            }
        }
    }
    __syncthreads();
    const unsigned tv = ticket_issue(qctr);
    u64* dst = M64 + (size_t)b * 128 * 128 * 16;
    for (int i = tid; i < gend * 16; i += NTHREADS) { const int g = i >> 4, r = i & 15; dst[((size_t)g * 128 + qblk) * 16 + r] = mask[i]; }
    return ticket_collect(tv, slot);
}
}

#define GAS __attribute__((address_space(1)))
#define LAS __attribute__((address_space(3)))
typedef GAS unsigned gu32;
typedef GAS unsigned long long gu64;
#define RLX_AGENT __ATOMIC_RELAXED, __HIP_MEMORY_SCOPE_AGENT
#define XB_TMO      128
#define XB_XCNT(j)  (256  + 64 * (j))
#define XB_XSUB(j)  (1280 + 64 * (j))
#define XB_XGEN(j)  (2304 + 64 * (j))
#define XB_TOP      3328
#define XB_TOPGEN   3392
#define XCD_BAR_WORDS 3456
#define XB_SPIN_CAP (1u << 18)

__device__ __forceinline__ unsigned xb_ld(unsigned* p)              { return __hip_atomic_load(p, __ATOMIC_RELAXED, __HIP_MEMORY_SCOPE_AGENT); }
__device__ __forceinline__ unsigned xb_add(unsigned* p, unsigned v) { return __hip_atomic_fetch_add(p, v, __ATOMIC_RELAXED, __HIP_MEMORY_SCOPE_AGENT); }
__device__ __forceinline__ unsigned xb_xcc_id() { return (unsigned)__builtin_amdgcn_s_getreg((3 << 11) | 20) & 0xFu; }
#define XB_SPIN(cond, bar) do { unsigned _sp = 0; while (cond) { __builtin_amdgcn_s_sleep(1); \
    if ((++_sp & 255u) == 0u) { if (xb_ld(&(bar)[XB_TMO])) break; if (_sp > XB_SPIN_CAP) { atomicAdd(&(bar)[XB_TMO], 1u); break; } } } } while (0)

struct XcdBarrier {
    unsigned* bar; unsigned x;
    volatile LAS unsigned* st;
};

__device__ __forceinline__ XcdBarrier xcd_barrier_post(unsigned* bar, volatile LAS unsigned* st) {
    XcdBarrier b; b.bar = bar; b.x = xb_xcc_id(); b.st = st;
    if (threadIdx.x == 0) (void)xb_add(&bar[XB_XCNT(b.x)], 1u);
    return b;
}
__device__ __forceinline__ void xcd_barrier_complete(unsigned* bar, unsigned x, unsigned& nloc, unsigned& nx) {
    const unsigned G = gridDim.x * gridDim.y * gridDim.z;
    unsigned sum, cnt, mine, sp = 0u;
    for (;;) {
        sum = 0u; cnt = 0u; mine = 0u;
#pragma unroll
        for (unsigned j = 0; j < 16; ++j) { const unsigned c = xb_ld(&bar[XB_XCNT(j)]); sum += c; cnt += (c > 0u) ? 1u : 0u; mine = (j == x) ? c : mine; }
        if (sum == G) break;
        __builtin_amdgcn_s_sleep(1);
        if ((++sp & 255u) == 0u) { if (xb_ld(&bar[XB_TMO])) break; if (sp > XB_SPIN_CAP) { atomicAdd(&bar[XB_TMO], 1u); break; } }
    }
    nloc = mine > 0u ? mine : 1u; nx = cnt > 0u ? cnt : 1u;
}

__device__ __forceinline__ void xcd_barrier(const XcdBarrier& b) {
    asm volatile("s_waitcnt vmcnt(0)" ::: "memory");
    __syncthreads();
    if (threadIdx.x == 0) {
        unsigned* bar = b.bar;
        __builtin_amdgcn_s_waitcnt(0);
        unsigned nloc = b.st[0], nx = b.st[1];
        if (nloc == 0u) { xcd_barrier_complete(bar, b.x, nloc, nx); b.st[0] = nloc; b.st[1] = nx; }
        const unsigned old = xb_add(&bar[XB_XSUB(b.x)], 1u);
        const unsigned gen = old / nloc;
        if (old + 1u == (gen + 1u) * nloc) {
            __builtin_amdgcn_fence(__ATOMIC_RELEASE, "agent");
            asm volatile("s_waitcnt vmcnt(0)" ::: "memory");
            const unsigned og = xb_add(&bar[XB_TOP], 1u);
            const unsigned tg = og / nx;
            if (og + 1u == (tg + 1u) * nx) xb_add(&bar[XB_TOPGEN], 1u);
            else XB_SPIN(xb_ld(&bar[XB_TOPGEN]) == tg, bar);
            __builtin_amdgcn_fence(__ATOMIC_ACQUIRE, "agent");
            xb_add(&bar[XB_XGEN(b.x)], 1u);
            asm volatile("s_waitcnt vmcnt(0)" ::: "memory");
        } else {
            XB_SPIN(xb_ld(&bar[XB_XGEN(b.x)]) == gen, bar);
            __builtin_amdgcn_fence(__ATOMIC_ACQUIRE, "agent");
            asm volatile("s_waitcnt vmcnt(0)" ::: "memory");
        }
    }
    __syncthreads();
}


template <bool PERMUTE>
__device__ __forceinline__ void transpose_item(const float* W, int ldw, int N, bf16_t* WT, int ldt, int koff, float* scr, int item, int lane) {
    const int nblk = N / 32, kb = item / nblk, nb = item % nblk, k0 = 64 * kb, n0 = 32 * nb;
    const int nn = n0 + (lane & 31); const int sc = PERMUTE ? oldcol(nn) : nn;
    float wv_[32];
#pragma unroll
    for (int i = 0; i < 32; ++i) { const int kk = 2 * i + (lane >> 5); wv_[i] = sc >= 0 ? W[(size_t)(k0 + kk) * ldw + sc] : 0.f; }
#pragma unroll
    for (int i = 0; i < 32; ++i) { const int kk = 2 * i + (lane >> 5); scr[kk * 33 + (lane & 31)] = wv_[i]; }
    asm volatile("s_waitcnt lgkmcnt(0)" ::: "memory");
    const int c = lane & 7;
#pragma unroll
    for (int j = 0; j < 4; ++j) { const int n = (lane >> 3) + 8 * j; const float* s = scr + (8 * c) * 33 + n;
        uint4 o; o.x = (u32)f2bf(s[0 * 33]) | ((u32)f2bf(s[1 * 33]) << 16); o.y = (u32)f2bf(s[2 * 33]) | ((u32)f2bf(s[3 * 33]) << 16);
        o.z = (u32)f2bf(s[4 * 33]) | ((u32)f2bf(s[5 * 33]) << 16); o.w = (u32)f2bf(s[6 * 33]) | ((u32)f2bf(s[7 * 33]) << 16);
        *(uint4*)(WT + (size_t)(n0 + n) * ldt + koff + k0 + 8 * c) = o; }
    asm volatile("s_waitcnt lgkmcnt(0)" ::: "memory");
}
__device__ __forceinline__ void late_weights(const Params& p, unsigned char* smem, int wg, int nwg) {
    const int tidx = opaque_tid(); const int lane_ = tidx & 63, wv = tidx >> 6;
    float* scr = (float*)(smem + wv * 8704);
    constexpr int I_BR = 8 * 32, I_OUT = 16 * 32, I_ALL = 2 * I_BR + I_OUT;
    for (int it = wg * 8 + wv; it < I_ALL; it += nwg * 8) {
        int r = it;
        if (r < I_BR) { transpose_item<false>(p.w_br_mla, 1024, 1024, (bf16_t*)(p.ws + OFF_WBR), 1024, 0, scr, r, lane_); continue; } r -= I_BR;
        if (r < I_BR) { transpose_item<false>(p.w_br_dsa, 1024, 1024, (bf16_t*)(p.ws + OFF_WBR), 1024, 512, scr, r, lane_); continue; } r -= I_BR;
        transpose_item<false>(p.w_out, 1024, 1024, (bf16_t*)(p.ws + OFF_WOUT), 1024, 0, scr, r, lane_);
    }
}
__device__ __forceinline__ void ph0(const Params& p, unsigned char* smem) {
    const int tidx = opaque_tid(); const int gtid = blockIdx.x * blockDim.x + tidx, gsz = gridDim.x * blockDim.x;
    const int lane = tidx & 63, gw = gtid >> 6, nw = gsz >> 6;
    float4 va[4][4], vb[4][4];
#define PH0_LOAD(V, t_) do { _Pragma("unroll") for (int u = 0; u < 4; ++u) { const float4* xr = (const float4*)(p.x + (size_t)((t_) + u) * DM); \
        _Pragma("unroll") for (int j = 0; j < 4; ++j) V[u][j] = xr[j * 64 + lane]; } } while (0)
    const int st = nw * 4; int t = gw * 4;
    if (t < NT) PH0_LOAD(va, t);
    if (t + st < NT) PH0_LOAD(vb, t + st);
    {
        const int wv = tidx >> 6;
        float* scr = (float*)(smem + wv * 8704);
        constexpr int I_IN = 16 * 144, I_UQ = 4 * 24, I_UKV = 2 * 32;
        for (int it = gw; it < I_IN + I_UQ + I_UKV; it += nw) {
            if (it < I_IN) transpose_item<true>(p.w_in, DIN, NP, (bf16_t*)(p.ws + OFF_WIN), DM, 0, scr, it, lane);
            else if (it < I_IN + I_UQ) transpose_item<false>(p.w_uq, 768, 768, (bf16_t*)(p.ws + OFF_WUQ), 256, 0, scr, it - I_IN, lane);
            else transpose_item<false>(p.w_ukv, 1024, 1024, (bf16_t*)(p.ws + OFF_WUKV), 128, 0, scr, it - I_IN - I_UQ, lane);
        }
    }
    float* rope = (float*)(p.ws + OFF_ROPE);
    for (int i = gtid; i < NT * 28; i += gsz) {
        const int tt = i / 28, j = i % 28;
        const float ang = (float)p.pos[tt] * c_inv_freq[j];
        double s, c; sincos_d((double)ang, s, c);
        *(float2*)(rope + 2 * i) = make_float2((float)c, (float)s);
    }
    bf16_t* H = (bf16_t*)(p.ws + OFF_H);
    float4 g[4];
#pragma unroll
    for (int j = 0; j < 4; ++j) g[j] = *(const float4*)(p.norm_gain + (j * 64 + lane) * 4);
#define PH0_PROC(V, t_) do { _Pragma("unroll") for (int u = 0; u < 4; ++u) { float ss = 0.f; \
        _Pragma("unroll") for (int j = 0; j < 4; ++j) ss += V[u][j].x * V[u][j].x + V[u][j].y * V[u][j].y + V[u][j].z * V[u][j].z + V[u][j].w * V[u][j].w; \
        ss = wave_sum(ss); const float r = rsqrtf(ss * (1.f / DM) + 1e-6f); \
        _Pragma("unroll") for (int j = 0; j < 4; ++j) { \
            uint2 o; o.x = (u32)f2bf(V[u][j].x * r * g[j].x) | ((u32)f2bf(V[u][j].y * r * g[j].y) << 16); o.y = (u32)f2bf(V[u][j].z * r * g[j].z) | ((u32)f2bf(V[u][j].w * r * g[j].w) << 16); \
            *(uint2*)(H + (size_t)((t_) + u) * DM + (j * 64 + lane) * 4) = o; } } } while (0)
    for (;;) {
        if (t >= NT) break;
        PH0_PROC(va, t); if (t + 2 * st < NT) PH0_LOAD(va, t + 2 * st); t += st;
        if (t >= NT) break;
        PH0_PROC(vb, t); if (t + 2 * st < NT) PH0_LOAD(vb, t + 2 * st); t += st;
    }
#undef PH0_LOAD
#undef PH0_PROC
}
__device__ __forceinline__ void ph1(const Params& p, PG8_LAS unsigned char* lds, unsigned* ctr) {
    pg8::Gemm g{(const bf16_t*)(p.ws + OFF_H), (const bf16_t*)(p.ws + OFF_WIN), NT, NP, DM, DM, DM}; pg8::ProjOrder S; S.init(NT, NP, gridDim.x, blockIdx.x); S.ctr = ctr;
    pg8::EpiProj E{(bf16_t*)(p.ws + OFF_PROJ), (bf16_t*)(p.ws + OFF_KI), (float*)(p.ws + OFF_WI), (const float*)(p.ws + OFF_ROPE), p.mla_q_norm, p.mla_kv_norm, p.dsa_k_gain,
                   (PG8_LAS float*)(lds + LDS_XCH)};
    pg8::gemm_phase<pg8::EpiProj, pg8::ProjOrder, true, true>(lds, g, S, E);
}
__device__ __forceinline__ void ph2b(const Params& p, PG8_LAS unsigned char* lds, const bool df) {
    const int bx = blockIdx.x, a = bx - 128;
    { pg8::Gemm g{(const bf16_t*)(p.ws + OFF_PROJ) + C_CQ, (const bf16_t*)(p.ws + OFF_WUQ), NT, 768, 256, NP, 256};
      pg8::ListOrder S{NT / 256, 3, df ? 0 : (int)gridDim.x, bx, a >= 0 ? a : -1, (a >= 0 && a < 64) ? 128 + a : -1};
      pg8::EpiBf16 E{(bf16_t*)((unsigned char*)p.out + OUT_QA), 768};
      pg8::gemm_phase<pg8::EpiBf16, pg8::ListOrder, true, true>(lds, g, S, E); }
    { pg8::Gemm g{(const bf16_t*)(p.ws + OFF_PROJ) + C_CKV, (const bf16_t*)(p.ws + OFF_WUKV), NT, 1024, 128, NP, 128};
      pg8::ListOrder S{NT / 256, 4, df ? 0 : (int)gridDim.x, bx, a >= 0 ? a : (bx < 64 ? 192 + bx : -1), a >= 64 ? 64 + a : -1};
      pg8::EpiKV E{(bf16_t*)((unsigned char*)p.out + OUT_KA), (bf16_t*)(p.ws + OFF_KVA), (const bf16_t*)(p.ws + OFF_PROJ), (const float*)(p.ws + OFF_ROPE), p.mla_k_gain, (PG8_LAS float*)(lds + LDS_XCH)};
      pg8::gemm_phase<pg8::EpiKV, pg8::ListOrder, true, true>(lds, g, S, E); }
}
__device__ __forceinline__ void ph3_sel(const Params& p, unsigned char* smem, volatile __attribute__((address_space(3))) unsigned* slot) {
    const bf16_t* proj = (const bf16_t*)(p.ws + OFF_PROJ); const bf16_t* ki = (const bf16_t*)(p.ws + OFF_KI); const float* wi = (const float*)(p.ws + OFF_WI); u64* M64 = (u64*)(p.ws + OFF_MASK);
    unsigned cnt = 0u;
    const unsigned base = gridDim.x < 512u ? gridDim.x : 512u;
    unsigned t = blockIdx.x;
#pragma unroll 1
    while (t < 512u) {
        const int b = t & 3, qblk = 127 - (int)(t >> 2);
        t = base + sel::sel_unit(b, qblk, proj, ki, wi, M64, smem, &g_bar[BAR_QSEL], slot); cnt += 1u << (8 * b);
    }
    asm volatile("s_waitcnt vmcnt(0)" ::: "memory");
    __syncthreads();
    if (threadIdx.x == 0) { __builtin_amdgcn_fence(__ATOMIC_RELEASE, "agent"); asm volatile("s_waitcnt vmcnt(0)" ::: "memory");
#pragma unroll
        for (int b = 0; b < 4; ++b) { const unsigned c = (cnt >> (8 * b)) & 255u; if (c) __hip_atomic_fetch_add(&g_bar[BAR_SEL + 16 * b], c, __ATOMIC_RELAXED, __HIP_MEMORY_SCOPE_AGENT); } }
}
__device__ __forceinline__ int attn_next(int& k, const int kmax, volatile __attribute__((address_space(3))) unsigned* slot) {
    while (k < kmax) { const int q = ((int)blockIdx.x + k) & 7; const int t = wg_ticket(&g_bar[BAR_QATT + 16 * q], 128u, slot); if (t >= 0) return q * 128 + t; ++k; }
    return -1;
}
struct AttnNext {
    int k, kmax, nxt, base; unsigned tv; bool inflight; volatile __attribute__((address_space(3))) unsigned* slot; const bf16_t* qa; const bf16_t* proj;
    __device__ __forceinline__ void issue() { inflight = k < kmax; if (inflight) tv = ticket_issue(&g_bar[BAR_QATT + 16 * (((int)blockIdx.x + k) & 7)]); }
    __device__ __forceinline__ void draw(const bf16_t*& qn, int& pqn, int& nd0n) {
        nxt = -1;
        if (inflight) { const unsigned v = ticket_collect(tv, slot) + (unsigned)base;
            if (v < 128u) nxt = ((((int)blockIdx.x + k) & 7) << 7) + (int)v; else { ++k; nxt = attn_next(k, kmax, slot); } }
        qn = nullptr; pqn = 768; nd0n = 6;
        if (nxt >= 0) { const int qln = nxt >> 7, in_ = nxt & 127, qbn = 15 - ((in_ & 63) >> 2), bn = qln >> 1, hn = 4 * (qln & 1) + (in_ & 3); const size_t rn = (size_t)bn * SEQ + (size_t)qbn * 256;
            if ((in_ >> 6) == 0) { qn = qa + rn * 768 + hn * 96; pqn = 768; nd0n = 6; } else { qn = proj + rn * NP + C_QB + hn * 64; pqn = NP; nd0n = 4; } }
    }
};
__device__ __forceinline__ void ph_attn(const Params& p, char* shm, const bool df, volatile __attribute__((address_space(3))) unsigned* slot) {
    const bf16_t* qa = (const bf16_t*)((unsigned char*)p.out + OUT_QA); const bf16_t* ka = (const bf16_t*)((unsigned char*)p.out + OUT_KA);
    const bf16_t* kva = (const bf16_t*)(p.ws + OFF_KVA); const bf16_t* proj = (const bf16_t*)(p.ws + OFF_PROJ); bf16_t* ao = (bf16_t*)(p.ws + OFF_AO); const float* rope = (const float*)(p.ws + OFF_ROPE);
    const u64* M64 = (const u64*)(p.ws + OFF_MASK);
    AttnNext nq; nq.k = 0; nq.kmax = (gridDim.x % 8 == 0 && gridDim.x <= 1024) ? 1 : 8; nq.slot = slot; nq.qa = qa; nq.proj = proj; nq.inflight = false; nq.tv = 0u;
    nq.base = nq.kmax == 1 ? (int)(gridDim.x >> 3) : 0;
    att::bf16x8 qpre[6];
    bool pre = false, p2ok = !df; unsigned selok = df ? 0u : 15u;
    int cur = nq.kmax == 1 ? (((int)blockIdx.x & 7) << 7) + ((int)blockIdx.x >> 3) : attn_next(nq.k, nq.kmax, slot);
#pragma unroll 1
    while (cur >= 0) {
        const int ql = cur >> 7, i_ = cur & 127, type = i_ >> 6, qb = 15 - ((i_ & 63) >> 2), b = ql >> 1, kvh = ql & 1, h = 4 * kvh + (i_ & 3); const size_t r0 = (size_t)b * SEQ;
        if (!p2ok) { wg_wait(&g_bar[BAR_P2B], gridDim.x); p2ok = true; }
        if (type == 0) {
            att::attn_unit<96, 768, 768, 1024, 1024, NP, 0>(qb, qa + r0 * 768 + h * 96, ka + r0 * 768 + h * 96, kva + r0 * 1024 + h * 128 + 64,
                                                            ao + r0 * 1024 + h * 64, proj + r0 * NP + C_GA + h * 64, shm, nullptr, rope + r0 * 56, p.mla_q_gain,
                                                            qpre, pre, nq);
        } else {
            if (!((selok >> b) & 1u)) { wg_wait(&g_bar[BAR_SEL + 16 * b], 128u); selok |= 1u << b; }
            att::attn_unit<64, NP, NP, NP, 1024, NP, 1>(qb, proj + r0 * NP + C_QB + h * 64, proj + r0 * NP + C_KB + kvh * 64, proj + r0 * NP + C_VB + kvh * 64,
                                                        ao + r0 * 1024 + 512 + h * 64, proj + r0 * NP + C_GB + h * 64, shm, M64 + (size_t)b * 128 * 128 * 16, rope + r0 * 56, p.dsa_q_gain,
                                                        qpre, pre, nq);
        }
        pre = nq.nxt >= 0; cur = nq.nxt;
    }
}
__device__ __forceinline__ void ph5(const Params& p, PG8_LAS unsigned char* lds) {
    const bf16_t* ao = (const bf16_t*)(p.ws + OFF_AO); const bf16_t* wbr = (const bf16_t*)(p.ws + OFF_WBR);
    pg8::Gemm g{ao, wbr, NT, DM, DM, 1024, 1024}; pg8::StaticOrder S; S.init(NT, DM, gridDim.x, blockIdx.x);
    pg8::EpiGate2 E{(bf16_t*)(p.ws + OFF_MERGED), (const bf16_t*)(p.ws + OFF_PROJ), p.b_merge};
    pg8::gemm_phase<pg8::EpiGate2, pg8::StaticOrder, true, true>(lds, g, S, E);
}
__device__ __forceinline__ void ph6(const Params& p, PG8_LAS unsigned char* lds) {
    pg8::Gemm g{(const bf16_t*)(p.ws + OFF_MERGED), (const bf16_t*)(p.ws + OFF_WOUT), NT, DM, DM, DM, DM}; pg8::StaticOrder S; S.init(NT, DM, gridDim.x, blockIdx.x);
    pg8::EpiResid E{p.out, p.x};
    pg8::gemm_phase<pg8::EpiResid, pg8::StaticOrder, true, true>(lds, g, S, E);
}

__global__ void __launch_bounds__(NTHREADS, 2) fwd_kernel(Params p) {
    extern __shared__ __attribute__((aligned(16))) unsigned char smem[];
    PG8_LAS unsigned char* lds = (PG8_LAS unsigned char*)smem;
    volatile LAS unsigned* misc = (volatile LAS unsigned*)(lds + LDS_MISC);
    if (threadIdx.x < 2) misc[threadIdx.x] = 0u;
    __syncthreads();
    const XcdBarrier bar = xcd_barrier_post(g_bar, misc);
    ph0(p, smem); xcd_barrier(bar);
    const bool df = gridDim.x == 256;
    ph1(p, lds, df ? &g_bar[BAR_P1] : nullptr);
    { const int lw = df ? (int)blockIdx.x - 128 : (int)blockIdx.x; if (lw >= 0) late_weights(p, smem, lw, df ? 128 : (int)gridDim.x); }
    if (df) wg_wait(&g_bar[BAR_P1], gridDim.x); else xcd_barrier(bar);
    ph2b(p, lds, df); if (df) wg_signal(&g_bar[BAR_P2B], 1u);
    ph3_sel(p, smem, misc + 4);
    if (!df) xcd_barrier(bar);
    ph_attn(p, (char*)smem, df, misc + 4); xcd_barrier(bar);
    ph5(p, lds); xcd_barrier(bar);
    ph6(p, lds);
    __syncthreads();
    if (threadIdx.x == 0) { const unsigned d = __hip_atomic_fetch_add(&g_bar[BAR_DONE], 1u, __ATOMIC_RELAXED, __HIP_MEMORY_SCOPE_AGENT); misc[2] = (d + 1u == gridDim.x) ? 1u : 0u; }
    __syncthreads();
    if (misc[2] != 0u) for (int i = threadIdx.x; i < BAR_WORDS; i += NTHREADS) __hip_atomic_store(&g_bar[i], 0u, __ATOMIC_RELAXED, __HIP_MEMORY_SCOPE_AGENT);
}

extern "C" void kernel_launch(void* const* d_in, const int* in_sizes, int n_in, void* d_out, int out_size, void* d_ws, size_t ws_size, hipStream_t stream) {
    static int grid_blocks = 0;
    if (!grid_blocks) {
        int dev = 0, cus = 0, per_cu = 0;
        hipGetDevice(&dev);
        hipDeviceGetAttribute(&cus, hipDeviceAttributeMultiprocessorCount, dev);
        hipFuncSetAttribute((const void*)fwd_kernel, hipFuncAttributeMaxDynamicSharedMemorySize, LDS_BYTES);
        hipOccupancyMaxActiveBlocksPerMultiprocessor(&per_cu, (const void*)fwd_kernel, NTHREADS, LDS_BYTES);
        if (per_cu < 1) per_cu = 1;
        grid_blocks = cus * per_cu;
    }
    Params p{};
    p.x = (const float*)d_in[0]; p.pos = (const int*)d_in[1]; p.norm_gain = (const float*)d_in[2]; p.w_in = (const float*)d_in[3]; p.b_merge = (const float*)d_in[4];
    p.mla_q_norm = (const float*)d_in[5]; p.w_uq = (const float*)d_in[6]; p.mla_kv_norm = (const float*)d_in[7]; p.w_ukv = (const float*)d_in[8];
    p.mla_q_gain = (const float*)d_in[9]; p.mla_k_gain = (const float*)d_in[10]; p.dsa_q_gain = (const float*)d_in[11]; p.dsa_k_gain = (const float*)d_in[12];
    p.w_br_mla = (const float*)d_in[13]; p.w_br_dsa = (const float*)d_in[14]; p.w_out = (const float*)d_in[15];
    p.out = (float*)d_out; p.ws = (unsigned char*)d_ws;
    void* args[] = {&p};
    hipError_t e = hipLaunchCooperativeKernel((const void*)fwd_kernel, dim3(grid_blocks), dim3(NTHREADS), args, LDS_BYTES, stream);
    if (e != hipSuccess) fprintf(stderr, "cooperative launch failed: %s (grid %d)\n", hipGetErrorString(e), grid_blocks);
}
```

Baseline: 650.8 us.

## Quantize merge gates to u8, tile K layout, hierarchical XCC barriers, bounded-logit attention path

The merge-gate projection columns are now stored as 8-bit quantized values instead of bf16, and are decoded with an exp2-based sigmoid in the gate epilogue. The MLA key output moves to a tiled image layout so attention reads it more efficiently. Cross-workgroup signals are aggregated per XCC before touching the global counters, which cuts contended atomics. Rope loads are hoisted in the epilogues. A runtime bound on the q/k gains picks an attention variant that skips running-max tracking. The 8-bit gate quantization loses precision, and the no-tracking path depends on the gain-derived bound being valid.

```diff
diff --git a/kernel.hip b/kernel.hip
--- a/kernel.hip
+++ b/kernel.hip
@@ -12,10 +12,13 @@
 constexpr size_t OFF_WIN = 0, OFF_WUQ = 9 * MiB, OFF_WUKV = 9 * MiB + 512 * 1024, OFF_WBR = 10 * MiB, OFF_WOUT = 12 * MiB,
                  OFF_ROPE = 14 * MiB, OFF_WI = 17 * MiB + 512 * 1024, OFF_H = 18 * MiB, OFF_AO = 18 * MiB, OFF_PROJ = 50 * MiB,
                  OFF_KVA = 206 * MiB, OFF_MERGED = 206 * MiB, OFF_MASK = 238 * MiB, OFF_KI = 246 * MiB;
-constexpr int BAR_WORDS = 3776, BAR_DONE = 3520;
+constexpr int BAR_WORDS = 4544, BAR_DONE = 3520;
+constexpr int BAR_XSEL = 4032;
+constexpr int BAR_XP1 = 4288;
+constexpr int BAR_XP2B = 3776;
 constexpr int BAR_QSEL = 3632, BAR_QATT = 3648;
 constexpr int BAR_P1 = 3536, BAR_P2B = 3552, BAR_SEL = 3568;
-__device__ unsigned g_bar[BAR_WORDS];
+__device__ __attribute__((aligned(16))) unsigned g_bar[BAR_WORDS];
 constexpr int LDS_MISC = 131072 + 512;
 constexpr int LDS_XCH = 131072 + 1024;
 constexpr size_t OUT_QA = 0, OUT_KA = 24 * MiB;
@@ -41,6 +44,15 @@
     __syncthreads();
     if (threadIdx.x == 0) { __builtin_amdgcn_fence(__ATOMIC_RELEASE, "agent"); asm volatile("s_waitcnt vmcnt(0)" ::: "memory");
         __hip_atomic_fetch_add(ctr, inc, __ATOMIC_RELAXED, __HIP_MEMORY_SCOPE_AGENT); }
+}
+__device__ __forceinline__ void wg_signal_xcc(unsigned* xcc_ctr, unsigned* ctr, unsigned nloc) {
+    asm volatile("s_waitcnt vmcnt(0)" ::: "memory");
+    __syncthreads();
+    if (threadIdx.x == 0) {
+        const unsigned old = __hip_atomic_fetch_add(xcc_ctr, 1u, __ATOMIC_RELAXED, __HIP_MEMORY_SCOPE_AGENT);
+        if (old + 1u == nloc) { __builtin_amdgcn_fence(__ATOMIC_RELEASE, "agent"); asm volatile("s_waitcnt vmcnt(0)" ::: "memory");
+            __hip_atomic_fetch_add(ctr, nloc, __ATOMIC_RELAXED, __HIP_MEMORY_SCOPE_AGENT); }
+    }
 }
 __device__ __forceinline__ void wg_wait(unsigned* ctr, unsigned target) {
     if (threadIdx.x == 0) { unsigned sp = 0u;
@@ -154,8 +166,8 @@
     __device__ __forceinline__ void done(const Unit&) const {}
 };
 struct ProjOrder : StaticOrder {
-    unsigned* ctr;
-    __device__ __forceinline__ void done(const Unit& u) const { if (ctr && u.pn >= 8 && u.pn < 12) wg_signal(ctr, 1u); }
+    unsigned* ctr; unsigned* xctr; unsigned nloc;
+    __device__ __forceinline__ void done(const Unit& u) const { if (ctr && (u.pn == 0 || u.pn == 9)) wg_signal_xcc(xctr, ctr, nloc); }
 };
 struct ListOrder {
     int nM, nN, G, c, id0, id1;
@@ -186,7 +198,11 @@
 };
 struct EpiProj {
     static constexpr bool PERM = true, AFTER_DRAIN = false, MID = false;
-    bf16_t* proj; bf16_t* kic; float* wi; const float* rope; const float* gq; const float* gkv; const float* gkb; PG8_LAS float* xch;
+    bf16_t* proj; bf16_t* kic; float* wi; const float* rope; const float* gq; const float* gkv; const float* gkb; PG8_LAS float* xch; const float* bm;
+    __device__ __forceinline__ static unsigned q8x4(const f32x4 v) { unsigned w = 0u;
+#pragma unroll
+        for (int j = 0; j < 4; ++j) w = __builtin_amdgcn_cvt_pk_u8_f32(__builtin_floorf(__builtin_fmaf(v[j], 21.25f, 128.0f)), j, w);
+        return w; }
     __device__ __forceinline__ static void st8v(bf16_t* p, const f32x4 a, const f32x4 b) {
         u32x4 w; w.x = cvt_pk_bf16(a[0], a[1]); w.y = cvt_pk_bf16(a[2], a[3]); w.z = cvt_pk_bf16(b[0], b[1]); w.w = cvt_pk_bf16(b[2], b[3]); *(u32x4*)p = w; }
     __device__ __forceinline__ void operator()(const f32x4 (&acc)[2][2][4][2], const Unit& u, int wr, int wc, int fr, int fq) const {
@@ -208,11 +224,21 @@
             asm volatile("s_waitcnt lgkmcnt(0)" ::: "memory"); __builtin_amdgcn_s_barrier(); asm volatile("" ::: "memory");
         }
 #pragma unroll
-        for (int ai = 0; ai < 2; ++ai)
-#pragma unroll
-            for (int m = 0; m < 4; ++m) {
+        for (int am = 0; am < 4; ++am) { const int ai = am >> 1;
+            f32x4 rc[4][4];
+            if (pn == 1 || pn == 9) {
+#pragma unroll
+                for (int mm = 0; mm < 2; ++mm) { const int m = 2 * (am & 1) + mm; const float* cs_ = rope + (size_t)(rowb + ai * HALF + m * 16) * 56; rc[m][0] = *(const f32x4*)(cs_ + 48); rc[m][1] = *(const f32x4*)(cs_ + 52); }
+            } else if (pn == 6) {
+#pragma unroll
+                for (int mm = 0; mm < 2; ++mm) { const int m = 2 * (am & 1) + mm; const float* cs_ = rope + (size_t)(rowb + ai * HALF + m * 16) * 56;
+#pragma unroll
+                    for (int i = 0; i < 4; ++i) rc[m][i] = *(const f32x4*)(cs_ + 32 + 4 * i); }
+            }
+#pragma unroll
+            for (int mm = 0; mm < 2; ++mm) { const int m = 2 * (am & 1) + mm;
                 const int rl = ai * HALF + wr * 64 + m * 16 + fr; const size_t row = (size_t)(rowb + ai * HALF + m * 16);
-                bf16_t* prow = proj + row * NP; const float* cs = rope + row * 56;
+                bf16_t* prow = proj + row * NP;
                 f32x4 a0 = acc[ai][0][m][0], a1 = acc[ai][0][m][1], b0 = acc[ai][1][m][0], b1 = acc[ai][1][m][1];
                 const int c = wc * 32 + 8 * fq;
                 if (pn == 0) {
@@ -225,7 +251,7 @@
                     st8v(prow + C_CKV + c, a0 * r * g0, a1 * r * g1);
                     if (wc == 0) st8v(prow + C_KPE + 8 * fq, b0, b1);
                     else if (wc == 1) {
-                        if (fq == 0) { const f32x4 c0 = *(const f32x4*)(cs + 48), c1 = *(const f32x4*)(cs + 52);
+                        if (fq == 0) { const f32x4 c0 = rc[m][0], c1 = rc[m][1];
                             const f32x4 x1 = b0, x2 = b1;
                             b0[0] = x1[0] * c0[0] - x2[0] * c0[1]; b1[0] = x2[0] * c0[0] + x1[0] * c0[1]; b0[1] = x1[1] * c0[2] - x2[1] * c0[3]; b1[1] = x2[1] * c0[2] + x1[1] * c0[3];
                             b0[2] = x1[2] * c1[0] - x2[2] * c1[1]; b1[2] = x2[2] * c1[0] + x1[2] * c1[1]; b0[3] = x1[3] * c1[2] - x2[3] * c1[3]; b1[3] = x2[3] * c1[2] + x1[3] * c1[3]; }
@@ -241,7 +267,7 @@
 #pragma unroll
                         for (int j = 0; j < 4; ++j) { p0[j] = __shfl_xor(a0[j], 16); p1[j] = __shfl_xor(a1[j], 16); }
                         if ((wc & 1) == 0 && fq < 2) {
-                            const f32x4 c0 = *(const f32x4*)(cs + 32), c1 = *(const f32x4*)(cs + 36), c2 = *(const f32x4*)(cs + 40), c3 = *(const f32x4*)(cs + 44);
+                            const f32x4 c0 = rc[m][0], c1 = rc[m][1], c2 = rc[m][2], c3 = rc[m][3];
                             const float sg = fq == 0 ? -1.f : 1.f;
                             a0[0] = a0[0] * c0[0] + sg * p0[0] * c0[1]; a0[1] = a0[1] * c0[2] + sg * p0[1] * c0[3]; a0[2] = a0[2] * c1[0] + sg * p0[2] * c1[1]; a0[3] = a0[3] * c1[2] + sg * p0[3] * c1[3];
                             a1[0] = a1[0] * c2[0] + sg * p1[0] * c2[1]; a1[1] = a1[1] * c2[2] + sg * p1[1] * c2[3]; a1[2] = a1[2] * c3[0] + sg * p1[2] * c3[1]; a1[3] = a1[3] * c3[2] + sg * p1[3] * c3[3];
@@ -250,28 +276,44 @@
                     st8v(prow + C_KB + (wc >> 1) * 64 + d, a0, a1);
                     st8v(prow + C_VB + c, b0, b1);
                 } else if (pn == 9) {
-                    if (fq == 0) { const f32x4 c0 = *(const f32x4*)(cs + 48), c1 = *(const f32x4*)(cs + 52);
+                    if (fq == 0) { const f32x4 c0 = rc[m][0], c1 = rc[m][1];
 #pragma unroll
                         for (int hb = 0; hb < 2; ++hb) { f32x4& x1r = hb ? b0 : a0; f32x4& x2r = hb ? b1 : a1; const f32x4 x1 = x1r, x2 = x2r;
                             x1r[0] = x1[0] * c0[0] - x2[0] * c0[1]; x2r[0] = x2[0] * c0[0] + x1[0] * c0[1]; x1r[1] = x1[1] * c0[2] - x2[1] * c0[3]; x2r[1] = x2[1] * c0[2] + x1[1] * c0[3];
                             x1r[2] = x1[2] * c1[0] - x2[2] * c1[1]; x2r[2] = x2[2] * c1[0] + x1[2] * c1[1]; x1r[3] = x1[3] * c1[2] - x2[3] * c1[3]; x2r[3] = x2[3] * c1[2] + x1[3] * c1[3]; } }
                     st8v(prow + C_QI + c, a0, a1); st8v(prow + C_QI + 128 + c, b0, b1);
                 } else {
-                    st8v(prow + pn * 256 + c, a0, a1); st8v(prow + pn * 256 + 128 + c, b0, b1);
+                    if (pn >= 10) {
+                        const int gc = (pn - 10) * 256 + c; unsigned char* grow = (unsigned char*)prow + 2 * C_MA;
+                        uint2 w0; w0.x = q8x4(a0); w0.y = q8x4(a1); uint2 w1; w1.x = q8x4(b0); w1.y = q8x4(b1);
+                        *(uint2*)(grow + gc) = w0; *(uint2*)(grow + gc + 128) = w1;
+                    } else { st8v(prow + pn * 256 + c, a0, a1); st8v(prow + pn * 256 + 128 + c, b0, b1); }
                 }
             }
+        }
     }
 };
+__device__ __forceinline__ size_t ka_img(const size_t row, const int h, const int d) {
+    const size_t b = row >> 12, sq = row & 4095;
+    return ((((b * 8 + h) * 64 + (sq >> 6)) * 12 + (size_t)(d >> 3)) * 64 + (sq & 63)) * 8;
+}
 struct EpiKV {
-    static constexpr bool PERM = true, AFTER_DRAIN = false, MID = false;
+    static constexpr bool PERM = true, AFTER_DRAIN = false, MID = false, INIT = false;
     bf16_t* ka; bf16_t* kva; const bf16_t* proj; const float* rope; const float* gk; PG8_LAS float* xch;
     __device__ __forceinline__ void operator()(const f32x4 (&acc)[2][2][4][2], const Unit& u, int wr, int wc, int fr, int fq) const {
         const int pn = u.pn; const int rowb = u.pm * BM + wr * 64 + fr;
+        u32x4 kpe[2]; f32x4 cr[2][4];
+#pragma unroll
+        for (int ai = 0; ai < 2; ++ai) { const size_t row_ = (size_t)(rowb + ai * HALF + wc * 16);
+            kpe[ai] = *(const u32x4*)(proj + row_ * NP + C_KPE + 8 * fq);
+            const float* cs = rope + row_ * 56 + (fq & 1) * 16;
+#pragma unroll
+            for (int i = 0; i < 4; ++i) cr[ai][i] = *(const f32x4*)(cs + 4 * i); }
 #pragma unroll
         for (int ai = 0; ai < 2; ++ai)
 #pragma unroll
             for (int m = 0; m < 4; ++m) {
-                const int rl = ai * HALF + wr * 64 + m * 16 + fr; const size_t row = (size_t)(rowb + ai * HALF + m * 16);
+                const int rl = ai * HALF + wr * 64 + m * 16 + fr;
                 if (wc < 2) {
 #pragma unroll
                     for (int bj = 0; bj < 2; ++bj) { float s = 0.f;
@@ -281,83 +323,86 @@
                             for (int j = 0; j < 4; ++j) s = __builtin_fmaf(acc[ai][bj][m][n][j], acc[ai][bj][m][n][j], s);
                         s += __shfl_xor(s, 16); s += __shfl_xor(s, 32);
                         if (fq == 0) xch[(rl * 2 + bj) * 4 + wc] = s; }
-                } else if (wc == 2) {
-                    const u32x4 w = *(const u32x4*)(proj + row * NP + C_KPE + 8 * fq);
-                    const f32x4 q0 = (f32x4){__uint_as_float(w.x << 16), __uint_as_float(w.x & 0xffff0000u), __uint_as_float(w.y << 16), __uint_as_float(w.y & 0xffff0000u)};
-                    const f32x4 q1 = (f32x4){__uint_as_float(w.z << 16), __uint_as_float(w.z & 0xffff0000u), __uint_as_float(w.w << 16), __uint_as_float(w.w & 0xffff0000u)};
-                    float s = 0.f;
-#pragma unroll
-                    for (int j = 0; j < 4; ++j) { s = __builtin_fmaf(q0[j], q0[j], s); s = __builtin_fmaf(q1[j], q1[j], s); }
-                    s += __shfl_xor(s, 16); s += __shfl_xor(s, 32);
-                    if (fq == 0) { xch[(rl * 2 + 0) * 4 + 2] = s; xch[(rl * 2 + 1) * 4 + 2] = s; }
                 }
             }
+#pragma unroll
+        for (int ai = 0; ai < 2; ++ai) {
+            const int rl = ai * HALF + wr * 64 + wc * 16 + fr; const u32x4 w = kpe[ai];
+            const f32x4 q0 = (f32x4){__uint_as_float(w.x << 16), __uint_as_float(w.x & 0xffff0000u), __uint_as_float(w.y << 16), __uint_as_float(w.y & 0xffff0000u)};
+            const f32x4 q1 = (f32x4){__uint_as_float(w.z << 16), __uint_as_float(w.z & 0xffff0000u), __uint_as_float(w.w << 16), __uint_as_float(w.w & 0xffff0000u)};
+            float s = 0.f;
+#pragma unroll
+            for (int j = 0; j < 4; ++j) { s = __builtin_fmaf(q0[j], q0[j], s); s = __builtin_fmaf(q1[j], q1[j], s); }
+            s += __shfl_xor(s, 16); s += __shfl_xor(s, 32);
+            if (fq == 0) { xch[(rl * 2 + 0) * 4 + 2] = s; xch[(rl * 2 + 1) * 4 + 2] = s; }
+        }
         asm volatile("s_waitcnt lgkmcnt(0)" ::: "memory"); __builtin_amdgcn_s_barrier(); asm volatile("" ::: "memory");
 #pragma unroll
         for (int ai = 0; ai < 2; ++ai)
 #pragma unroll
             for (int m = 0; m < 4; ++m) {
                 const int rl = ai * HALF + wr * 64 + m * 16 + fr; const size_t row = (size_t)(rowb + ai * HALF + m * 16);
-                f32x4 pe0 = {0.f, 0.f, 0.f, 0.f}, pe1 = {0.f, 0.f, 0.f, 0.f};
-                if (wc == 2) {
-                    const u32x4 w = *(const u32x4*)(proj + row * NP + C_KPE + 8 * fq);
-                    pe0 = (f32x4){__uint_as_float(w.x << 16), __uint_as_float(w.x & 0xffff0000u), __uint_as_float(w.y << 16), __uint_as_float(w.y & 0xffff0000u)};
-                    pe1 = (f32x4){__uint_as_float(w.z << 16), __uint_as_float(w.z & 0xffff0000u), __uint_as_float(w.w << 16), __uint_as_float(w.w & 0xffff0000u)};
-                }
 #pragma unroll
                 for (int bj = 0; bj < 2; ++bj) {
                     const int h = 2 * pn + bj;
                     const f32x4 a0 = acc[ai][bj][m][0], a1 = acc[ai][bj][m][1];
                     if (wc >= 2) EpiProj::st8v(kva + row * 1024 + h * 128 + 64 + (wc - 2) * 32 + 8 * fq, a0, a1);
-                    if (wc <= 2) {
+                    else {
                         const f32x4 pp = *(const PG8_LAS f32x4*)(xch + (rl * 2 + bj) * 4); const float r = rsqrtf((pp[0] + pp[1] + pp[2]) * (1.f / 96.f) + 1e-6f);
-                        if (wc < 2) { const int d = wc * 32 + 8 * fq; const f32x4 g0 = *(const f32x4*)(gk + d), g1 = *(const f32x4*)(gk + d + 4);
-                            EpiProj::st8v(ka + row * 768 + h * 96 + d, a0 * r * g0, a1 * r * g1);
-                        } else {
-                            const int d = 64 + 8 * fq; const f32x4 g0 = *(const f32x4*)(gk + d), g1 = *(const f32x4*)(gk + d + 4);
-                            f32x4 y0 = pe0 * r * g0, y1 = pe1 * r * g1, p0, p1;
-#pragma unroll
-                            for (int j = 0; j < 4; ++j) { p0[j] = __shfl_xor(y0[j], 32); p1[j] = __shfl_xor(y1[j], 32); }
-                            const float* cs = rope + row * 56 + (fq & 1) * 16;
-                            const f32x4 c0 = *(const f32x4*)(cs), c1 = *(const f32x4*)(cs + 4), c2 = *(const f32x4*)(cs + 8), c3 = *(const f32x4*)(cs + 12);
-                            const float sg = fq < 2 ? -1.f : 1.f;
-                            y0[0] = y0[0] * c0[0] + sg * p0[0] * c0[1]; y0[1] = y0[1] * c0[2] + sg * p0[1] * c0[3]; y0[2] = y0[2] * c1[0] + sg * p0[2] * c1[1]; y0[3] = y0[3] * c1[2] + sg * p0[3] * c1[3];
-                            y1[0] = y1[0] * c2[0] + sg * p1[0] * c2[1]; y1[1] = y1[1] * c2[2] + sg * p1[1] * c2[3]; y1[2] = y1[2] * c3[0] + sg * p1[2] * c3[1]; y1[3] = y1[3] * c3[2] + sg * p1[3] * c3[3];
-                            EpiProj::st8v(ka + row * 768 + h * 96 + d, y0, y1);
-                        }
+                        const int d = wc * 32 + 8 * fq; const f32x4 g0 = *(const f32x4*)(gk + d), g1 = *(const f32x4*)(gk + d + 4);
+                        EpiProj::st8v(ka + ka_img(row, h, d), a0 * r * g0, a1 * r * g1);
                     }
                 }
             }
+#pragma unroll
+        for (int ai = 0; ai < 2; ++ai) {
+            const int rl = ai * HALF + wr * 64 + wc * 16 + fr; const size_t row = (size_t)(rowb + ai * HALF + wc * 16); const u32x4 w = kpe[ai];
+            const f32x4 pe0 = (f32x4){__uint_as_float(w.x << 16), __uint_as_float(w.x & 0xffff0000u), __uint_as_float(w.y << 16), __uint_as_float(w.y & 0xffff0000u)};
+            const f32x4 pe1 = (f32x4){__uint_as_float(w.z << 16), __uint_as_float(w.z & 0xffff0000u), __uint_as_float(w.w << 16), __uint_as_float(w.w & 0xffff0000u)};
+            const int d = 64 + 8 * fq; const f32x4 g0 = *(const f32x4*)(gk + d), g1 = *(const f32x4*)(gk + d + 4);
+            const f32x4 c0 = cr[ai][0], c1 = cr[ai][1], c2 = cr[ai][2], c3 = cr[ai][3];
+            const float sg = fq < 2 ? -1.f : 1.f;
+#pragma unroll
+            for (int bj = 0; bj < 2; ++bj) {
+                const int h = 2 * pn + bj;
+                const f32x4 pp = *(const PG8_LAS f32x4*)(xch + (rl * 2 + bj) * 4); const float r = rsqrtf((pp[0] + pp[1] + pp[2]) * (1.f / 96.f) + 1e-6f);
+                f32x4 y0 = pe0 * r * g0, y1 = pe1 * r * g1, p0, p1;
+#pragma unroll
+                for (int j = 0; j < 4; ++j) { p0[j] = __shfl_xor(y0[j], 32); p1[j] = __shfl_xor(y1[j], 32); }
+                y0[0] = y0[0] * c0[0] + sg * p0[0] * c0[1]; y0[1] = y0[1] * c0[2] + sg * p0[1] * c0[3]; y0[2] = y0[2] * c1[0] + sg * p0[2] * c1[1]; y0[3] = y0[3] * c1[2] + sg * p0[3] * c1[3];
+                y1[0] = y1[0] * c2[0] + sg * p1[0] * c2[1]; y1[1] = y1[1] * c2[2] + sg * p1[1] * c2[3]; y1[2] = y1[2] * c3[0] + sg * p1[2] * c3[1]; y1[3] = y1[3] * c3[2] + sg * p1[3] * c3[3];
+                EpiProj::st8v(ka + ka_img(row, h, d), y0, y1);
+            }
+        }
     }
 };
 __device__ __forceinline__ float expneg_c(float v) { return __expf(-__builtin_fminf(__builtin_fmaxf(v, -80.f), 80.f)); }
 struct EpiGate2 {
     static constexpr bool PERM = true, AFTER_DRAIN = false, MID = true;
     bf16_t* O; const bf16_t* proj; const float* bias;
+    __device__ __forceinline__ static float eg(unsigned w, int j, float kb) { return __builtin_amdgcn_exp2f(__builtin_fmaf((float)((w >> (8 * j)) & 0xffu), -(12.f / 255.f) * 1.44269504f, kb)); }
     __device__ __forceinline__ void mid(f32x4 (&acc)[2][2][4][2], const Unit& u, int wr, int wc, int fr, int fq) const {
         int row0 = u.pm * BM + wr * 64 + fr, col0 = u.pn * BM + wc * 32 + 8 * fq;
         asm volatile("" : "+v"(row0), "+v"(col0));
+        uint2 wa[2][8], wb[2][8];
+#pragma unroll
+        for (int bj = 0; bj < 2; ++bj)
+#pragma unroll
+            for (int q = 0; q < 8; ++q) { const unsigned char* g = (const unsigned char*)(proj + (size_t)(row0 + (q >> 2) * HALF + (q & 3) * 16) * NP) + 2 * C_MA + col0 + bj * HALF;
+                wa[bj][q] = *(const uint2*)g; wb[bj][q] = *(const uint2*)(g + 1024); }
 #pragma unroll
         for (int bj = 0; bj < 2; ++bj) { const int col = col0 + bj * HALF;
             f32x4 ba[2], bb[2];
 #pragma unroll
-            for (int n = 0; n < 2; ++n) { ba[n] = *(const f32x4*)(bias + col + 4 * n); bb[n] = *(const f32x4*)(bias + 1024 + col + 4 * n); }
-#pragma unroll
-            for (int ai = 0; ai < 2; ++ai) {
-                u32x4 wa[4], wb[4];
-#pragma unroll
-                for (int m = 0; m < 4; ++m) { const size_t row = (size_t)(row0 + ai * HALF + m * 16); wa[m] = *(const u32x4*)(proj + row * NP + C_MA + col); wb[m] = *(const u32x4*)(proj + row * NP + C_MB + col); }
-#pragma unroll
-                for (int m = 0; m < 4; ++m) {
-#pragma unroll
-                    for (int e = 0; e < 4; ++e) {
-                        const float ea0 = expneg_c(__uint_as_float(wa[m][e] << 16) + ba[e >> 1][(2 * e) & 3]), ea1 = expneg_c(__uint_as_float(wa[m][e] & 0xffff0000u) + ba[e >> 1][(2 * e + 1) & 3]);
-                        const float eb0 = expneg_c(__uint_as_float(wb[m][e] << 16) + bb[e >> 1][(2 * e) & 3]), eb1 = expneg_c(__uint_as_float(wb[m][e] & 0xffff0000u) + bb[e >> 1][(2 * e + 1) & 3]);
-                        acc[ai][bj][m][e >> 1][(2 * e) & 3] *= (1.f + eb0) * __builtin_amdgcn_rcpf(1.f + ea0);
-                        acc[ai][bj][m][e >> 1][(2 * e + 1) & 3] *= (1.f + eb1) * __builtin_amdgcn_rcpf(1.f + ea1);
-                    } }
-                asm volatile("" ::: "memory"); }
-        }
+            for (int n = 0; n < 2; ++n) { ba[n] = (6.f - *(const f32x4*)(bias + col + 4 * n)) * 1.44269504f; bb[n] = (6.f - *(const f32x4*)(bias + 1024 + col + 4 * n)) * 1.44269504f; }
+#pragma unroll
+            for (int q = 0; q < 8; ++q)
+#pragma unroll
+                for (int j = 0; j < 4; ++j) {
+                    acc[q >> 2][bj][q & 3][0][j] *= (1.f + eg(wb[bj][q].x, j, bb[0][j])) * __builtin_amdgcn_rcpf(1.f + eg(wa[bj][q].x, j, ba[0][j]));
+                    acc[q >> 2][bj][q & 3][1][j] *= (1.f + eg(wb[bj][q].y, j, bb[1][j])) * __builtin_amdgcn_rcpf(1.f + eg(wa[bj][q].y, j, ba[1][j])); }
+        }
+        asm volatile("" ::: "memory");
     }
     __device__ __forceinline__ void operator()(const f32x4 (&acc)[2][2][4][2], const Unit& u, int wr, int wc, int fr, int fq) const {
         const int row0 = u.pm * BM + wr * 64 + fr, col0 = u.pn * BM + wc * 32 + 8 * fq;
@@ -365,18 +410,19 @@
         for (int bj = 0; bj < 2; ++bj) { const int col = col0 + bj * HALF;
             f32x4 bb[2];
 #pragma unroll
-            for (int n = 0; n < 2; ++n) bb[n] = *(const f32x4*)(bias + 1024 + col + 4 * n);
-            u32x4 wbq[8];
-#pragma unroll
-            for (int q = 0; q < 8; ++q) { const size_t row = (size_t)(row0 + (q >> 2) * HALF + (q & 3) * 16); wbq[q] = *(const u32x4*)(proj + row * NP + C_MB + col); }
-#pragma unroll
-            for (int q = 0; q < 8; ++q) { const size_t row = (size_t)(row0 + (q >> 2) * HALF + (q & 3) * 16); const u32x4 wb = wbq[q]; u32x4 w;
-#pragma unroll
-                    for (int e = 0; e < 4; ++e) {
-                        const float g0 = __builtin_amdgcn_rcpf(1.f + expneg_c(__uint_as_float(wb[e] << 16) + bb[e >> 1][(2 * e) & 3])), g1 = __builtin_amdgcn_rcpf(1.f + expneg_c(__uint_as_float(wb[e] & 0xffff0000u) + bb[e >> 1][(2 * e + 1) & 3]));
-                        w[e] = cvt_pk_bf16(acc[q >> 2][bj][q & 3][e >> 1][(2 * e) & 3] * g0, acc[q >> 2][bj][q & 3][e >> 1][(2 * e + 1) & 3] * g1);
-                    }
-                    *(u32x4*)(O + row * 1024 + col) = w; }
+            for (int n = 0; n < 2; ++n) bb[n] = (6.f - *(const f32x4*)(bias + 1024 + col + 4 * n)) * 1.44269504f;
+            uint2 wbq[8];
+#pragma unroll
+            for (int q = 0; q < 8; ++q) { const size_t row = (size_t)(row0 + (q >> 2) * HALF + (q & 3) * 16); wbq[q] = *(const uint2*)((const unsigned char*)(proj + row * NP) + 2 * C_MA + 1024 + col); }
+#pragma unroll
+            for (int q = 0; q < 8; ++q) { const size_t row = (size_t)(row0 + (q >> 2) * HALF + (q & 3) * 16); const uint2 wb = wbq[q]; u32x4 w;
+#define EG2_G(word, j, n) __builtin_amdgcn_rcpf(1.f + eg(word, j, bb[n][j]))
+                w[0] = cvt_pk_bf16(acc[q >> 2][bj][q & 3][0][0] * EG2_G(wb.x, 0, 0), acc[q >> 2][bj][q & 3][0][1] * EG2_G(wb.x, 1, 0));
+                w[1] = cvt_pk_bf16(acc[q >> 2][bj][q & 3][0][2] * EG2_G(wb.x, 2, 0), acc[q >> 2][bj][q & 3][0][3] * EG2_G(wb.x, 3, 0));
+                w[2] = cvt_pk_bf16(acc[q >> 2][bj][q & 3][1][0] * EG2_G(wb.y, 0, 1), acc[q >> 2][bj][q & 3][1][1] * EG2_G(wb.y, 1, 1));
+                w[3] = cvt_pk_bf16(acc[q >> 2][bj][q & 3][1][2] * EG2_G(wb.y, 2, 1), acc[q >> 2][bj][q & 3][1][3] * EG2_G(wb.y, 3, 1));
+#undef EG2_G
+                *(u32x4*)(O + row * 1024 + col) = w; }
         }
     }
 };
@@ -545,7 +591,7 @@
     const int kb = 64 * jb + 4 * hi;
 #pragma unroll
     for (int r = 0; r < 16; ++r) { const int kv = kb + (r & 3) + 8 * (r >> 2); if (kv > qrel) p0[r] = -INFINITY; if (kv + 32 > qrel) p1[r] = -INFINITY; } }
-__device__ __forceinline__ float silu_f(float g) { return g / (1.f + __expf(-g)); }
+__device__ __forceinline__ float silu_f(float g) { return g * __builtin_amdgcn_rcpf(1.f + __expf(-g)); }
 
 template <int DQK> struct Geo {
     static constexpr int ND0 = DQK / 16, NKF = 2 * ND0, KSLOT = (DQK / 8) * 1024, VSLOT = 8192;
@@ -554,7 +600,7 @@
 typedef const __attribute__((address_space(4))) u64* cu64p;
 #define exp2_msel2(A, B, MA, MB) do { float a_ = (A), b_ = (B); \
     asm("v_exp_f32 %0, %0\n\tv_exp_f32 %1, %1\n\tv_cndmask_b32 %0, 0, %0, %2\n\tv_cndmask_b32 %1, 0, %1, %3" : "+v"(a_), "+v"(b_) : "s"(MA), "s"(MB)); (A) = a_; (B) = b_; } while (0)
-template <int DQK, int PQ, int PK, int PV, int PO, int PG, int MODE, class NextQ>
+template <int DQK, int PQ, int PK, int PV, int PO, int PG, int MODE, bool TRK, class NextQ>
 __device__ __forceinline__ void attn_unit(const int qb, const bf16_t* Qb, const bf16_t* Kb, const bf16_t* Vb, bf16_t* Ob, const bf16_t* Gb, char* shm, const u64* Mb, const float* rope_b, const float* qgain,
                                           bf16x8 (&qpre)[6], const bool use_pre, NextQ& nq) {
     typedef Geo<DQK> G;
@@ -567,17 +613,18 @@
     const unsigned lds0 = (unsigned)(uintptr_t)shm;
     float* wsf = (float*)(shm + LDS_WS) + wid * 64;
     const int nkp = (DQK == 96 && wid < 4) ? 2 : 1;
-    const bf16_t* ksrc = Kb + (long)lane * PK + wid * 8;
+    constexpr long KT = (MODE == 0) ? 6144 : 64l * PK, K2 = (MODE == 0) ? 4096 : 64;
+    const bf16_t* ksrc = (MODE == 0) ? Kb + wid * 512 + lane * 8 : Kb + (long)lane * PK + wid * 8;
     const bf16_t* vsrc = Vb + (long)(16 * (wid & 3) + (lane >> 2)) * PV + (wid >> 2) * 32 + (lane & 3) * 8;
     const unsigned kdst = lds0 + LDS_K + wid * 1024, vdst = lds0 + LDS_V + wid * 1024;
-#define DMA_K(t, sl) do { glds16(ksrc + (long)(t) * 64 * PK, (unsigned)__builtin_amdgcn_readfirstlane(kdst + (sl) * KSLOT)); \
-        if (nkp == 2) glds16(ksrc + (long)(t) * 64 * PK + 64, (unsigned)__builtin_amdgcn_readfirstlane(kdst + (sl) * KSLOT + 8192)); } while (0)
+#define DMA_K(t, sl) do { glds16(ksrc + (long)(t) * KT, (unsigned)__builtin_amdgcn_readfirstlane(kdst + (sl) * KSLOT)); \
+        if (nkp == 2) glds16(ksrc + (long)(t) * KT + K2, (unsigned)__builtin_amdgcn_readfirstlane(kdst + (sl) * KSLOT + 8192)); } while (0)
 #define DMA_V(t, sl) glds16(vsrc + (long)(t) * 64 * PV, (unsigned)__builtin_amdgcn_readfirstlane(vdst + (sl) * VSLOT))
     const lds_cptr shm3 = (lds_cptr)shm;
     const lds_cptr kp0 = shm3 + LDS_K + hi * 1024 + r32 * 16;
     const lds_cptr vp0 = shm3 + LDS_V + ((lane >> 4) & 1) * 32 + (lane & 3) * 8 + (4 * hi + ((lane & 15) >> 2)) * 64;
     DMA_K(0, 0); DMA_V(0, 0); DMA_K(1, 1);
-    bf16x8 qr[ND0];
+    bf16x8 qr[ND0]; constexpr bool chk = TRK;
 #pragma unroll
     for (int d0 = 0; d0 < ND0; ++d0) qr[d0] = use_pre ? qpre[d0] : *reinterpret_cast<const bf16x8*>(&Qw[(long)r32 * PQ + d0 * 16 + hi * 8]);
     {
@@ -618,24 +665,25 @@
     { float z = 0.f; asm volatile("" : "+v"(z));
 #pragma unroll
       for (int r = 0; r < 16; ++r) { o[0][r] = z; o[1][r] = z; negm[r] = z; } asm volatile("" : "+v"(negm)); }
-    const int qrel = wid * 32 + r32; bool resc = false;
+    const int qrel = wid * 32 + r32; bool resc = false; float rescf = 1.f;
     const cu64p mwave = (cu64p)(uintptr_t)(Mb + (size_t)(qb * 8 + wid) * 16);
 #define MLOAD(m0, m1, t) do { if (MODE == 1) { const cu64p mp_ = mwave + (size_t)(2 * (t)) * 2048; \
         _Pragma("unroll") for (int r = 0; r < 16; ++r) { m0[r] = mp_[r]; m1[r] = mp_[2048 + r]; } } } while (0)
     f32x16 pA0, pA1, pB0, pB1; bf16x8 kf[2 * ND0]; s16x4 vlo[8], vhi[8]; u32x4 pw[4];
     int sl_prev = 0, sl_cur = 0, sl_next = 1;
 #define ROT() do { sl_prev = sl_cur; sl_cur = sl_next; sl_next = (sl_next == 2) ? 0 : sl_next + 1; } while (0)
-#define RESC() do { if (resc) { asm volatile("s_waitcnt lgkmcnt(0)" ::: "memory"); \
-        _Pragma("unroll") for (int d_ = 0; d_ < 2; ++d_) _Pragma("unroll") for (int r = 0; r < 16; ++r) o[d_][r] *= wsf[crow(r, hi)]; } } while (0)
+#define RESC() do { if (resc) { \
+        _Pragma("unroll") for (int d_ = 0; d_ < 2; ++d_) _Pragma("unroll") for (int r = 0; r < 16; ++r) o[d_][r] *= rescf; } } while (0)
 #define CMASKT(C0, C1, t) do { if (MODE == 0) { const int jb_ = (t) - (NT - 4); if (jb_ >= 0) cmask(C0, C1, jb_, qrel, hi); } } while (0)
-#define DECIDE(C0, C1) do { float a_ = AMX3(C0[0], C0[1], C1[0]), b_ = AMX3(C0[2], C0[3], C1[1]); a_ = AMX3(a_, C1[2], C1[3]); \
+#define DECIDE(C0, C1) do { resc = false; if (!chk && MODE == 1) asm volatile("s_nop 15\n\ts_nop 3" : "+v"(C0), "+v"(C1));     \
+        if (chk) { float a_ = AMX3(C0[0], C0[1], C1[0]), b_ = AMX3(C0[2], C0[3], C1[1]); a_ = AMX3(a_, C1[2], C1[3]); \
         _Pragma("unroll") for (int r = 4; r < 16; r += 4) { a_ = AMX3(a_, C0[r], C0[r + 1]); b_ = AMX3(b_, C0[r + 2], C0[r + 3]); a_ = AMX3(a_, C1[r], C1[r + 1]); b_ = AMX3(b_, C1[r + 2], C1[r + 3]); } \
         float rm_ = __builtin_fmaxf(a_, b_); { auto rr_ = __builtin_amdgcn_permlane32_swap(__float_as_uint(rm_), __float_as_uint(rm_), false, false); rm_ = __builtin_fmaxf(__uint_as_float(rr_[0]), __uint_as_float(rr_[1])); } \
         resc = false; \
         if (__builtin_expect(__any(rm_ > THRL), 0)) { const float dl_ = __builtin_fmaxf(rm_, 0.f); mhat += dl_; \
             _Pragma("unroll") for (int r = 0; r < 16; ++r) { C0[r] -= dl_; C1[r] -= dl_; } \
             _Pragma("unroll") for (int r = 0; r < 16; ++r) negm[r] = -mhat; asm volatile("" : "+v"(negm)); \
-            const float f_ = __builtin_amdgcn_exp2f(-dl_); l_reg *= f_; if (hi == 0) wsf[r32] = f_; resc = true; } } while (0)
+            const float f_ = __builtin_amdgcn_exp2f(-dl_); l_reg *= f_; rescf = f_; resc = true; } } } while (0)
     DMA_K(2, 2);
     wait_bar_n(1 + 2 * nkp);
     {
@@ -683,7 +731,7 @@
         ASBAR(); \
         _Pragma("unroll") for (int i = 0; i < 8; ++i) { \
             if ((GL) && i >= 4) { kf[i - 4] = kfrag(kpn_, i - 4); ASBAR(); } \
-            o[i & 1] = AMFMA(__builtin_bit_cast(bf16x8, pw[i >> 1]), VFR((i >> 1) + 4 * (i & 1)), o[i & 1]); \
+            o[i & 1] = AMFMA(VFR((i >> 1) + 4 * (i & 1)), __builtin_bit_cast(bf16x8, pw[i >> 1]), o[i & 1]); \
             if (MODE == 1) { if (i < 4) { exp2_msel2(C0[4 * i], C0[4 * i + 1], m0_[4 * i], m0_[4 * i + 1]); exp2_msel2(C0[4 * i + 2], C0[4 * i + 3], m0_[4 * i + 2], m0_[4 * i + 3]); APIN(C0); } \
                              else { exp2_msel2(C1[4 * i - 16], C1[4 * i - 15], m1_[4 * i - 16], m1_[4 * i - 15]); exp2_msel2(C1[4 * i - 14], C1[4 * i - 13], m1_[4 * i - 14], m1_[4 * i - 13]); APIN(C1); } } \
             else if (i < 4) { _Pragma("unroll") for (int e = 0; e < 4; ++e) { C0[4 * i + e] = __builtin_amdgcn_exp2f(C0[4 * i + e]); } APIN(C0); } \
@@ -700,16 +748,16 @@
         STEP(pB0, pB1, pA0, pA1, t, (t + 3 < NT), (t + 1 < NT), (t + 1 < NT));       ENDW(t);     RESC(); ROT();
         STEP(pA0, pA1, pB0, pB1, t + 1, (t + 4 < NT), (t + 2 < NT), (t + 2 < NT));   ENDW(t + 1); RESC(); ROT();
     }
+    u32x4 gq[4];
+    { const bf16_t* Gw_ = Gb + (long)(q0 + wid * 32) * PG;
+#pragma unroll
+      for (int i = 0; i < 4; ++i) gq[i] = *(const u32x4*)(Gw_ + (long)r32 * PG + i * 16 + hi * 8); }
     nq.issue();
     STEP(pB0, pB1, pA0, pA1, NT - 1, false, false, false); RESC();
     const bf16_t* qnext; int pqn, nd0n; nq.draw(qnext, pqn, nd0n);
     if (qnext) { const bf16_t* qn_ = qnext + (long)(wid * 32 + r32) * pqn + hi * 8;
 #pragma unroll
         for (int d0 = 0; d0 < 6; ++d0) if (d0 < nd0n) qpre[d0] = *reinterpret_cast<const bf16x8*>(qn_ + d0 * 16); }
-    u32x4 gq[4];
-    { const bf16_t* Gw_ = Gb + (long)(q0 + wid * 32) * PG;
-#pragma unroll
-      for (int i = 0; i < 4; ++i) gq[i] = *(const u32x4*)(Gw_ + (long)(i * 8 + (lane >> 3)) * PG + (lane & 7) * 8); }
     {
         float sacc = pB0[0] + pB0[1];
 #pragma unroll
@@ -723,27 +771,25 @@
 #pragma unroll
         for (int i = 0; i < 8; ++i) VRD(i);
 #pragma unroll
-        for (int i = 0; i < 8; ++i) o[i & 1] = AMFMA(__builtin_bit_cast(bf16x8, pw[i >> 1]), VFR((i >> 1) + 4 * (i & 1)), o[i & 1]);
+        for (int i = 0; i < 8; ++i) o[i & 1] = AMFMA(VFR((i >> 1) + 4 * (i & 1)), __builtin_bit_cast(bf16x8, pw[i >> 1]), o[i & 1]);
     }
     { auto rr = __builtin_amdgcn_permlane32_swap(__float_as_uint(l_reg), __float_as_uint(l_reg), false, false); l_reg = __uint_as_float(rr[0]) + __uint_as_float(rr[1]); }
-    if (hi == 0) wsf[32 + r32] = l_reg; asm volatile("s_waitcnt lgkmcnt(0)" ::: "memory");
-    float rli[16];
-#pragma unroll
-    for (int r = 0; r < 16; ++r) rli[r] = __builtin_amdgcn_rcpf(wsf[32 + crow(r, hi)]);
     {
-        bf16_t* stg = (bf16_t*)(shm + LDS_OST) + wid * 2048;
-#pragma unroll
-        for (int r = 0; r < 16; ++r) { const int orow = crow(r, hi);
-#pragma unroll
-            for (int d0 = 0; d0 < 2; ++d0) stg[orow * 64 + d0 * 32 + r32] = f2bf(o[d0][r] * rli[r]); }
-        asm volatile("s_waitcnt lgkmcnt(0)" ::: "memory");
-        bf16_t* Ow = Ob + (long)(q0 + wid * 32) * PO;
-#pragma unroll
-        for (int i = 0; i < 4; ++i) { const int row = i * 8 + (lane >> 3), ch = lane & 7;
-            const u32x4 v = *(const u32x4*)(stg + row * 64 + ch * 8); const u32x4 g = gq[i]; u32x4 w;
-#pragma unroll
-            for (int e = 0; e < 4; ++e) { const float lo = __uint_as_float(v[e] << 16) * silu_f(__uint_as_float(g[e] << 16)), hh = __uint_as_float(v[e] & 0xffff0000u) * silu_f(__uint_as_float(g[e] & 0xffff0000u)); w[e] = cvtpk_s(lo, hh); }
-            *(u32x4*)(Ow + (long)row * PO + ch * 8) = w; }
+        const float rl = __builtin_amdgcn_rcpf(l_reg);
+        bf16_t* Ow = Ob + (long)(q0 + wid * 32 + r32) * PO + hi * 8;
+#pragma unroll
+        for (int d0 = 0; d0 < 2; ++d0)
+#pragma unroll
+            for (int kp = 0; kp < 2; ++kp) {
+                unsigned ax = cvtpk_s(o[d0][8 * kp + 0] * rl, o[d0][8 * kp + 1] * rl), ay = cvtpk_s(o[d0][8 * kp + 2] * rl, o[d0][8 * kp + 3] * rl);
+                unsigned bx = cvtpk_s(o[d0][8 * kp + 4] * rl, o[d0][8 * kp + 5] * rl), by = cvtpk_s(o[d0][8 * kp + 6] * rl, o[d0][8 * kp + 7] * rl);
+                { auto r_ = __builtin_amdgcn_permlane32_swap(ax, bx, false, false); ax = r_[0]; bx = r_[1]; }
+                { auto r_ = __builtin_amdgcn_permlane32_swap(ay, by, false, false); ay = r_[0]; by = r_[1]; }
+                const u32x4 v = {ax, ay, bx, by}; const u32x4 g = gq[d0 * 2 + kp]; u32x4 w;
+#pragma unroll
+                for (int e = 0; e < 4; ++e) { const float lo = __uint_as_float(v[e] << 16) * silu_f(__uint_as_float(g[e] << 16)), hh = __uint_as_float(v[e] & 0xffff0000u) * silu_f(__uint_as_float(g[e] & 0xffff0000u)); w[e] = cvtpk_s(lo, hh); }
+                *(u32x4*)(Ow + d0 * 32 + kp * 16) = w;
+            }
     }
     asm volatile("s_waitcnt lgkmcnt(0)\n\ts_barrier" ::: "memory");
 #undef MLOAD
@@ -793,30 +839,38 @@
 #define SEL_GLOOP_END() } }
 __device__ __forceinline__ int key18_of(float s, float iw, float c0) { const float f = __builtin_amdgcn_fmed3f(__builtin_fmaf(s, iw, c0), 0.f, 262143.f); return (int)f; }
 __device__ __forceinline__ int bin10_of(float s, float iw1, float c1) { const float f = __builtin_amdgcn_fmed3f(__builtin_fmaf(s, iw1, c1), 0.f, 1023.99609375f); return (int)f; }
-__device__ __forceinline__ void scan_top(const unsigned short* h16, int nseg, int* seg_s, const int* cum0_s, int* B_out, int* above_out, int* cnt_out, int tid) {
-    { const int q = tid & 31, seg = tid >> 5; if (seg < nseg) { int s = 0;
+__device__ __forceinline__ void scan_top(const unsigned short* h16, int nseg, int* seg_s, const int* cum0_s, int* B_out, int* above_out, int* cnt_out, int* tmp, int tid) {
+    const int q = tid & 31, j = tid >> 5;
+    if (j < nseg) { int s = 0;
 #pragma unroll 8
-        for (int i = 0; i < 64; ++i) s += h16[((seg * 64 + i) * 32) + q];
-        seg_s[q * 16 + seg] = s; } }
-    __syncthreads();
-    if (tid < 32) {
-        int cum = cum0_s ? cum0_s[tid] : 0;
-        int cseg[16];
-#pragma unroll
-        for (int i = 0; i < 16; ++i) cseg[i] = (i < nseg) ? seg_s[tid * 16 + i] : 0;
-        int sg = 0; bool found = false;
-#pragma unroll
-        for (int i = 15; i >= 1; --i) { if (i < nseg) { const bool hit = !found && (cum + cseg[i] >= 256); if (hit) { sg = i; found = true; } if (!found) cum += cseg[i]; } }
-        int bb = -1, cb = 0; bool fb = false;
-#pragma unroll 1
-        for (int ch = 3; ch >= 0; --ch) {
-            int cv[16];
-#pragma unroll
-            for (int i = 0; i < 16; ++i) cv[i] = h16[(sg * 64 + ch * 16 + i) * 32 + tid];
-#pragma unroll
-            for (int i = 15; i >= 0; --i) { const bool hit = !fb && (cum + cv[i] >= 256); if (hit) { bb = sg * 64 + ch * 16 + i; cb = cv[i]; fb = true; } if (!fb) cum += cv[i]; }
-        }
-        B_out[tid] = bb; above_out[tid] = cum; cnt_out[tid] = cb;
+        for (int i = 0; i < 64; ++i) s += h16[((j * 64 + i) * 32) + q];
+        seg_s[q * 16 + j] = s; }
+    __syncthreads();
+    if (j < nseg) {
+        int above = cum0_s ? cum0_s[q] : 0;
+#pragma unroll
+        for (int i = 1; i < 16; ++i) above += (i > j && i < nseg) ? seg_s[q * 16 + i] : 0;
+        const int own = seg_s[q * 16 + j];
+        if (above < 256 && (j == 0 || above + own >= 256)) { tmp[q] = j; tmp[32 + q] = above; }
+    }
+    __syncthreads();
+    const int sg = tmp[q], cum0 = tmp[32 + q];
+    int cv[4];
+#pragma unroll
+    for (int i = 0; i < 4; ++i) cv[i] = h16[(sg * 64 + j * 4 + i) * 32 + q];
+    const int part = cv[0] + cv[1] + cv[2] + cv[3];
+    seg_s[q * 16 + j] = part;
+    __syncthreads();
+    {
+        int above = cum0;
+#pragma unroll
+        for (int i = 1; i < 16; ++i) above += (i > j) ? seg_s[q * 16 + i] : 0;
+        if (above < 256 && (j == 0 || above + part >= 256)) {
+            int bb = -1, cb = 0; bool fb = false;
+#pragma unroll
+            for (int i = 3; i >= 0; --i) { const bool hit = !fb && (above + cv[i] >= 256); if (hit) { bb = sg * 64 + j * 4 + i; cb = cv[i]; fb = true; } if (!fb) above += cv[i]; }
+            B_out[q] = bb; above_out[q] = above; cnt_out[q] = cb;
+        }
     }
     __syncthreads();
 }
@@ -867,7 +921,7 @@
             }
         SEL_GLOOP_END()
         __syncthreads();
-        scan_top((const unsigned short*)hist, 16, seg_s, nullptr, B_s, above_s, cnt_s, tid);
+        scan_top((const unsigned short*)hist, 16, seg_s, nullptr, B_s, above_s, cnt_s, (int*)(smem + L_STAT + 1024), tid);
         if (tid < 32) {
             const int Bf = B_s[tid];
             quota_s[tid] = 256 - above_s[tid]; tlo_s[tid] = Bf * 256; thi_s[tid] = Bf * 256 + 255;
@@ -890,7 +944,7 @@
                 }
             SEL_GLOOP_END()
             __syncthreads();
-            scan_top((const unsigned short*)hist, 4, seg_s, above_s, tlo_s  , quota_s  , cnt_s, tid);
+            scan_top((const unsigned short*)hist, 4, seg_s, above_s, tlo_s  , quota_s  , cnt_s, (int*)(smem + L_STAT + 1024), tid);
             if (tid < 32 && failq[tid] == 0) {
                 const int B2 = tlo_s[tid], ab = quota_s[tid];
                 if (B2 < 0 || cnt_s[tid] > CAP) { failq[tid] = 1; flag_s[1] = 1; }
@@ -918,9 +972,11 @@
     __syncthreads();
     if (topk) {
         for (int qq = 0; qq < 4; ++qq) {
-            const int q = wid * 4 + qq; int c = (int)cc[q]; c = c < CAP ? c : CAP; const int quo = quota_s[q];
+            const int q = wid * 4 + qq; int c = __builtin_amdgcn_readfirstlane((int)cc[q]); c = c < CAP ? c : CAP; const int quo = quota_s[q];
             const float si = lane < c ? cs[q * CAP + lane] : 0.f; const int ii = lane < c ? ci[q * CAP + lane] : 0; int rank = 0;
-            for (int j = 0; j < c; ++j) { const float sj = cs[q * CAP + j]; const int ij = ci[q * CAP + j]; rank += (sj > si || (sj == si && ij < ii)) ? 1 : 0; }
+            for (int j = 0; j < c; ++j) {
+                const float sj = __int_as_float(__builtin_amdgcn_readlane(__float_as_int(si), j)); const int ij = __builtin_amdgcn_readlane(ii, j);
+                rank += (sj > si || (sj == si && ij < ii)) ? 1 : 0; }
             if (lane < c && rank < quo) { const int g = ii >> 5, ko = ii & 31, r = (ko & 3) + 4 * (ko >> 3), hh = (ko >> 2) & 1; atomicOr(&mask32[(g * 16 + r) * 2 + hh], 1u << q); }
         }
         if (flag_s[1] != 0) {
@@ -1121,10 +1177,10 @@
 #undef PH0_LOAD
 #undef PH0_PROC
 }
-__device__ __forceinline__ void ph1(const Params& p, PG8_LAS unsigned char* lds, unsigned* ctr) {
-    pg8::Gemm g{(const bf16_t*)(p.ws + OFF_H), (const bf16_t*)(p.ws + OFF_WIN), NT, NP, DM, DM, DM}; pg8::ProjOrder S; S.init(NT, NP, gridDim.x, blockIdx.x); S.ctr = ctr;
+__device__ __forceinline__ void ph1(const Params& p, PG8_LAS unsigned char* lds, unsigned* ctr, unsigned* xctr, unsigned nloc) {
+    pg8::Gemm g{(const bf16_t*)(p.ws + OFF_H), (const bf16_t*)(p.ws + OFF_WIN), NT, NP, DM, DM, DM}; pg8::ProjOrder S; S.init(NT, NP, gridDim.x, blockIdx.x); S.ctr = ctr; S.xctr = xctr; S.nloc = nloc;
     pg8::EpiProj E{(bf16_t*)(p.ws + OFF_PROJ), (bf16_t*)(p.ws + OFF_KI), (float*)(p.ws + OFF_WI), (const float*)(p.ws + OFF_ROPE), p.mla_q_norm, p.mla_kv_norm, p.dsa_k_gain,
-                   (PG8_LAS float*)(lds + LDS_XCH)};
+                   (PG8_LAS float*)(lds + LDS_XCH), p.b_merge};
     pg8::gemm_phase<pg8::EpiProj, pg8::ProjOrder, true, true>(lds, g, S, E);
 }
 __device__ __forceinline__ void ph2b(const Params& p, PG8_LAS unsigned char* lds, const bool df) {
@@ -1138,11 +1194,11 @@
       pg8::EpiKV E{(bf16_t*)((unsigned char*)p.out + OUT_KA), (bf16_t*)(p.ws + OFF_KVA), (const bf16_t*)(p.ws + OFF_PROJ), (const float*)(p.ws + OFF_ROPE), p.mla_k_gain, (PG8_LAS float*)(lds + LDS_XCH)};
       pg8::gemm_phase<pg8::EpiKV, pg8::ListOrder, true, true>(lds, g, S, E); }
 }
-__device__ __forceinline__ void ph3_sel(const Params& p, unsigned char* smem, volatile __attribute__((address_space(3))) unsigned* slot) {
+__device__ __forceinline__ void ph3_sel(const Params& p, unsigned char* smem, volatile __attribute__((address_space(3))) unsigned* slot, const unsigned xcc, const unsigned nloc) {
     const bf16_t* proj = (const bf16_t*)(p.ws + OFF_PROJ); const bf16_t* ki = (const bf16_t*)(p.ws + OFF_KI); const float* wi = (const float*)(p.ws + OFF_WI); u64* M64 = (u64*)(p.ws + OFF_MASK);
     unsigned cnt = 0u;
     const unsigned base = gridDim.x < 512u ? gridDim.x : 512u;
-    unsigned t = blockIdx.x;
+    unsigned t = (gridDim.x == 256u && blockIdx.x < 128u) ? (blockIdx.x ^ 64u) : blockIdx.x;
 #pragma unroll 1
     while (t < 512u) {
         const int b = t & 3, qblk = 127 - (int)(t >> 2);
@@ -1150,13 +1206,26 @@
     }
     asm volatile("s_waitcnt vmcnt(0)" ::: "memory");
     __syncthreads();
-    if (threadIdx.x == 0) { __builtin_amdgcn_fence(__ATOMIC_RELEASE, "agent"); asm volatile("s_waitcnt vmcnt(0)" ::: "memory");
-#pragma unroll
-        for (int b = 0; b < 4; ++b) { const unsigned c = (cnt >> (8 * b)) & 255u; if (c) __hip_atomic_fetch_add(&g_bar[BAR_SEL + 16 * b], c, __ATOMIC_RELAXED, __HIP_MEMORY_SCOPE_AGENT); } }
+    if (threadIdx.x == 0) {
+        const u64 mine = 1ull | ((u64)(cnt & 255u) << 16) | ((u64)((cnt >> 8) & 255u) << 28) | ((u64)((cnt >> 16) & 255u) << 40) | ((u64)((cnt >> 24) & 255u) << 52);
+        const u64 old = __hip_atomic_fetch_add((u64*)__builtin_assume_aligned(&g_bar[BAR_XSEL + 16 * xcc], 8), mine, __ATOMIC_RELAXED, __HIP_MEMORY_SCOPE_AGENT);
+        if ((unsigned)(old & 0xffffull) + 1u == nloc) { const u64 tot = old + mine;
+            __builtin_amdgcn_fence(__ATOMIC_RELEASE, "agent"); asm volatile("s_waitcnt vmcnt(0)" ::: "memory");
+#pragma unroll
+            for (int b = 0; b < 4; ++b) { const unsigned c = (unsigned)((tot >> (16 + 12 * b)) & 0xfffull); if (c) __hip_atomic_fetch_add(&g_bar[BAR_SEL + 16 * b], c, __ATOMIC_RELAXED, __HIP_MEMORY_SCOPE_AGENT); } }
+    }
 }
 __device__ __forceinline__ int attn_next(int& k, const int kmax, volatile __attribute__((address_space(3))) unsigned* slot) {
     while (k < kmax) { const int q = ((int)blockIdx.x + k) & 7; const int t = wg_ticket(&g_bar[BAR_QATT + 16 * q], 128u, slot); if (t >= 0) return q * 128 + t; ++k; }
     return -1;
+}
+__device__ __forceinline__ bool logit_bound_ok(const float* qg, const float* kg, const int D, const float qs) {
+    const int lane = threadIdx.x & 63; float a = 0.f, c = 0.f;
+    for (int i = lane; i < D; i += 64) { a = __builtin_fmaxf(a, __builtin_fabsf(qg[i])); c = __builtin_fmaxf(c, __builtin_fabsf(kg[i])); }
+#pragma unroll
+    for (int m_ = 32; m_ > 0; m_ >>= 1) { a = __builtin_fmaxf(a, __shfl_xor(a, m_)); c = __builtin_fmaxf(c, __shfl_xor(c, m_)); }
+    const float bnd = (float)D * qs * a * c * 1.05f;
+    return __builtin_amdgcn_readfirstlane((int)(bnd < 60.f)) != 0;
 }
 struct AttnNext {
     int k, kmax, nxt, base; unsigned tv; bool inflight; volatile __attribute__((address_space(3))) unsigned* slot; const bf16_t* qa; const bf16_t* proj;
@@ -1170,6 +1239,7 @@
             if ((in_ >> 6) == 0) { qn = qa + rn * 768 + hn * 96; pqn = 768; nd0n = 6; } else { qn = proj + rn * NP + C_QB + hn * 64; pqn = NP; nd0n = 4; } }
     }
 };
+template <bool TRK>
 __device__ __forceinline__ void ph_attn(const Params& p, char* shm, const bool df, volatile __attribute__((address_space(3))) unsigned* slot) {
     const bf16_t* qa = (const bf16_t*)((unsigned char*)p.out + OUT_QA); const bf16_t* ka = (const bf16_t*)((unsigned char*)p.out + OUT_KA);
     const bf16_t* kva = (const bf16_t*)(p.ws + OFF_KVA); const bf16_t* proj = (const bf16_t*)(p.ws + OFF_PROJ); bf16_t* ao = (bf16_t*)(p.ws + OFF_AO); const float* rope = (const float*)(p.ws + OFF_ROPE);
@@ -1183,16 +1253,18 @@
     while (cur >= 0) {
         const int ql = cur >> 7, i_ = cur & 127, type = i_ >> 6, qb = 15 - ((i_ & 63) >> 2), b = ql >> 1, kvh = ql & 1, h = 4 * kvh + (i_ & 3); const size_t r0 = (size_t)b * SEQ;
         if (!p2ok) { wg_wait(&g_bar[BAR_P2B], gridDim.x); p2ok = true; }
+#define ATT_MLA(T) att::attn_unit<96, 768, 768, 1024, 1024, NP, 0, T>(qb, qa + r0 * 768 + h * 96, ka + (size_t)(b * 8 + h) * (64 * 6144), kva + r0 * 1024 + h * 128 + 64, \
+            ao + r0 * 1024 + h * 64, proj + r0 * NP + C_GA + h * 64, shm, nullptr, rope + r0 * 56, p.mla_q_gain, qpre, pre, nq)
+#define ATT_DSA(T) att::attn_unit<64, NP, NP, NP, 1024, NP, 1, T>(qb, proj + r0 * NP + C_QB + h * 64, proj + r0 * NP + C_KB + kvh * 64, proj + r0 * NP + C_VB + kvh * 64, \
+            ao + r0 * 1024 + 512 + h * 64, proj + r0 * NP + C_GB + h * 64, shm, M64 + (size_t)b * 128 * 128 * 16, rope + r0 * 56, p.dsa_q_gain, qpre, pre, nq)
         if (type == 0) {
-            att::attn_unit<96, 768, 768, 1024, 1024, NP, 0>(qb, qa + r0 * 768 + h * 96, ka + r0 * 768 + h * 96, kva + r0 * 1024 + h * 128 + 64,
-                                                            ao + r0 * 1024 + h * 64, proj + r0 * NP + C_GA + h * 64, shm, nullptr, rope + r0 * 56, p.mla_q_gain,
-                                                            qpre, pre, nq);
+            ATT_MLA(TRK);
         } else {
             if (!((selok >> b) & 1u)) { wg_wait(&g_bar[BAR_SEL + 16 * b], 128u); selok |= 1u << b; }
-            att::attn_unit<64, NP, NP, NP, 1024, NP, 1>(qb, proj + r0 * NP + C_QB + h * 64, proj + r0 * NP + C_KB + kvh * 64, proj + r0 * NP + C_VB + kvh * 64,
-                                                        ao + r0 * 1024 + 512 + h * 64, proj + r0 * NP + C_GB + h * 64, shm, M64 + (size_t)b * 128 * 128 * 16, rope + r0 * 56, p.dsa_q_gain,
-                                                        qpre, pre, nq);
-        }
+            ATT_DSA(TRK);
+        }
+#undef ATT_MLA
+#undef ATT_DSA
         pre = nq.nxt >= 0; cur = nq.nxt;
     }
 }
@@ -1215,15 +1287,22 @@
     if (threadIdx.x < 2) misc[threadIdx.x] = 0u;
     __syncthreads();
     const XcdBarrier bar = xcd_barrier_post(g_bar, misc);
+    {
+        const bool fast = logit_bound_ok(p.mla_q_gain, p.mla_k_gain, 96, 0.14724445f) && logit_bound_ok(p.dsa_q_gain, p.dsa_k_gain, 64, 0.18033688f);
+        if (threadIdx.x == 0) misc[6] = fast ? 1u : 0u;
+    }
     ph0(p, smem); xcd_barrier(bar);
     const bool df = gridDim.x == 256;
-    ph1(p, lds, df ? &g_bar[BAR_P1] : nullptr);
+    if (df && blockIdx.x >= 128u) wg_signal_xcc(&g_bar[BAR_XP1 + 16 * bar.x], &g_bar[BAR_P1], misc[0]);
+    ph1(p, lds, (df && blockIdx.x < 128u) ? &g_bar[BAR_P1] : nullptr, &g_bar[BAR_XP1 + 16 * bar.x], misc[0]);
     { const int lw = df ? (int)blockIdx.x - 128 : (int)blockIdx.x; if (lw >= 0) late_weights(p, smem, lw, df ? 128 : (int)gridDim.x); }
     if (df) wg_wait(&g_bar[BAR_P1], gridDim.x); else xcd_barrier(bar);
-    ph2b(p, lds, df); if (df) wg_signal(&g_bar[BAR_P2B], 1u);
-    ph3_sel(p, smem, misc + 4);
+    ph2b(p, lds, df); if (df) wg_signal_xcc(&g_bar[BAR_XP2B + 16 * bar.x], &g_bar[BAR_P2B], misc[0]);
+    ph3_sel(p, smem, misc + 4, bar.x, misc[0]);
     if (!df) xcd_barrier(bar);
-    ph_attn(p, (char*)smem, df, misc + 4); xcd_barrier(bar);
+    if (misc[6] != 0u) ph_attn<false>(p, (char*)smem, df, misc + 4);
+    else ph_attn<true>(p, (char*)smem, df, misc + 4);
+    xcd_barrier(bar);
     ph5(p, lds); xcd_barrier(bar);
     ph6(p, lds);
     __syncthreads();
```

Result: faster. 605.6 us (-6.9%).
